# Performance work log

Hardware: AMD Instinct MI355X
Metric: run time of the kernel (lower is better)

The kernel has to match this reference:

```python
"""Hybrid decoder trunk: DEPTH layers with parallel head groups (causal multi-scale pooling mixer and RWKV-7 time mixing), a squared-ReLU MLP channel mixer and gated per-layer input embeddings.

Inputs:  x (BATCH, SEQ, D_MODEL) float32 residual stream; p (DEPTH, BATCH, SEQ, D_PLE) float32 per-layer embeddings; plus learned parameters stacked over layers.
Output:  (BATCH, SEQ, D_MODEL) after a final RMSNorm.
"""
import jax, jax.numpy as jnp
from jax import lax

D_MODEL = 2048
BATCH = 4
SEQ = 4096
DEPTH = 4

MIX_WIDTH = D_MODEL
POOL_WIDTH = MIX_WIDTH // 2
RWKV_WIDTH = MIX_WIDTH - POOL_WIDTH
POOL_WINDOWS = (2, 4, 8, 16)
N_POOL_GROUPS = len(POOL_WINDOWS)
POOL_GROUP = POOL_WIDTH // N_POOL_GROUPS
HEAD_SIZE = 64
N_RWKV_HEADS = RWKV_WIDTH // HEAD_SIZE
D_DECAY_LORA = 64
D_AAA_LORA = 64
D_MV_LORA = 32
D_GATE_LORA = 160
D_FF = 4 * D_MODEL
D_PLE = 256
NORM_EPS = 1e-6
GN_EPS = 64e-5
SHIFT_WIDTH = 3 * RWKV_WIDTH + D_DECAY_LORA + D_AAA_LORA + D_GATE_LORA
IN_WIDTH = POOL_WIDTH + SHIFT_WIDTH


def rms_norm(x, g):
    xf = x.astype(jnp.float32)
    y = xf * lax.rsqrt(jnp.mean(xf * xf, axis=-1, keepdims=True) + NORM_EPS)
    return (y * g.astype(jnp.float32)).astype(x.dtype)


def token_shift(z, mu):
    zf = z.astype(jnp.float32)
    z_prev = jnp.pad(zf, ((0, 0), (1, 0), (0, 0)))[:, :-1]
    return zf + (z_prev - zf) * mu.astype(jnp.float32)


def causal_multiscale_pool(u):
    B, T, _ = u.shape
    uf = u.astype(jnp.float32).reshape(B, T, N_POOL_GROUPS, POOL_GROUP)
    cs = jnp.cumsum(uf, axis=1)
    t = jnp.arange(T)
    outs = []
    for gi, win in enumerate(POOL_WINDOWS):
        c = cs[:, :, gi]
        lagged = jnp.pad(c, ((0, 0), (win, 0), (0, 0)))[:, :T]
        cnt = jnp.minimum(t + 1, win).astype(jnp.float32)[None, :, None]
        outs.append((c - lagged) / cnt - uf[:, :, gi])
    return jnp.stack(outs, axis=2)


def wkv7_scan(r, decay, k, v, a_vec, b_vec):
    B, T, H, N = r.shape
    xs = tuple(jnp.swapaxes(z, 0, 1) for z in (r, decay, k, v, a_vec, b_vec))

    def step(S, inp):
        r_t, w_t, k_t, v_t, a_t, b_t = inp
        sa = jnp.einsum('bhij,bhj->bhi', S, a_t)
        S = S * w_t[:, :, None, :] + sa[..., None] * b_t[:, :, None, :] + v_t[..., None] * k_t[:, :, None, :]
        y = jnp.einsum('bhij,bhj->bhi', S, r_t)
        return S, y

    S0 = jnp.zeros((B, H, N, N), jnp.float32)
    _, y = lax.scan(step, S0, xs)
    return jnp.swapaxes(y, 0, 1)


def rwkv7_time_mix(zr, zk, zv, zw, za, zg, zvr, v_first, w0, w_up, a0, a_up, g_up,
                   v0, v_up, k_k, k_a, r_k, gn_g, gn_b):
    f32 = jnp.float32
    B, T, _ = zr.shape
    H, N = N_RWKV_HEADS, HEAD_SIZE
    r = zr
    k = zk
    v = zv
    w = -jax.nn.softplus(-(w0.astype(f32) + jnp.tanh(zw) @ w_up.astype(f32))) - 0.5
    decay = jnp.exp(-jnp.exp(w))
    a = jax.nn.sigmoid(a0.astype(f32) + za @ a_up.astype(f32))
    g = jax.nn.sigmoid(zg) @ g_up.astype(f32)
    if zvr is None:
        v_first = v
    else:
        v = v + (v_first - v) * jax.nn.sigmoid(v0.astype(f32) + zvr @ v_up.astype(f32))
    hs = lambda z: z.reshape(B, T, H, N)
    kk = hs(k * k_k.astype(f32))
    kk = kk / jnp.maximum(jnp.linalg.norm(kk, axis=-1, keepdims=True), 1e-12)
    k = k * (1.0 + (a - 1.0) * k_a.astype(f32))
    r_h, k_h, v_h, a_h = hs(r), hs(k), hs(v), hs(a)
    y = wkv7_scan(r_h, hs(decay), k_h, v_h, -kk, kk * a_h)
    mu = jnp.mean(y, axis=-1, keepdims=True)
    var = jnp.mean(jnp.square(y - mu), axis=-1, keepdims=True)
    y = (y - mu) * lax.rsqrt(var + GN_EPS) * gn_g.astype(f32).reshape(H, N) + gn_b.astype(f32).reshape(H, N)
    y = y + jnp.sum(r_h * k_h * r_k.astype(f32), axis=-1, keepdims=True) * v_h
    return y.reshape(B, T, RWKV_WIDTH) * g, v_first


def setup_inputs(seed: int = 0) -> dict:
    key = jax.random.key(seed)
    ks = iter(jax.random.split(key, 40))
    f32 = jnp.float32

    def nrm(shape, scale):
        return jax.random.normal(next(ks), shape, f32) * scale

    def unif(shape, lo, hi):
        return jax.random.uniform(next(ks), shape, f32, minval=lo, maxval=hi)

    L, Lm1, D, R = DEPTH, DEPTH - 1, D_MODEL, RWKV_WIDTH
    return {
        "x": nrm((BATCH, SEQ, D), 1.0),
        "p": nrm((DEPTH, BATCH, SEQ, D_PLE), 1.0),
        "attn_norm": 1.0 + nrm((L, D), 0.02),
        "w_in": nrm((L, D, IN_WIDTH), D ** -0.5),
        "mu_shift": unif((L, SHIFT_WIDTH), 0.0, 1.0),
        "w_vres_dn": nrm((Lm1, D, D_MV_LORA), D ** -0.5),
        "mu_vres": unif((Lm1, D_MV_LORA), 0.0, 1.0),
        "v0": nrm((Lm1, R), 0.5),
        "v_up": nrm((Lm1, D_MV_LORA, R), D_MV_LORA ** -0.5),
        "pool_w": nrm((L, N_POOL_GROUPS, POOL_GROUP, POOL_GROUP), POOL_GROUP ** -0.5),
        "pool_scale": 0.5 + nrm((L, POOL_WIDTH), 0.1),
        "w0": unif((L, R), -4.0, 1.0),
        "w_up": nrm((L, D_DECAY_LORA, R), D_DECAY_LORA ** -0.5),
        "a0": nrm((L, R), 0.3),
        "a_up": nrm((L, D_AAA_LORA, R), D_AAA_LORA ** -0.5),
        "g_up": nrm((L, D_GATE_LORA, R), D_GATE_LORA ** -0.5),
        "k_k": 0.85 + nrm((L, R), 0.05),
        "k_a": 1.0 + nrm((L, R), 0.05),
        "r_k": nrm((L, N_RWKV_HEADS, HEAD_SIZE), 0.1),
        "gn_g": 1.0 + nrm((L, R), 0.02),
        "gn_b": nrm((L, R), 0.02),
        "w_out": nrm((L, MIX_WIDTH, D), MIX_WIDTH ** -0.5),
        "mlp_norm": 1.0 + nrm((L, D), 0.02),
        "w_ffn_up": nrm((L, D, D_FF), D ** -0.5),
        "w_ffn_down": nrm((L, D_FF, D), D_FF ** -0.5),
        "ple_norm": 1.0 + nrm((L, D), 0.02),
        "w_ple_gate": nrm((L, D, D), D ** -0.5),
        "w_ple_proj": nrm((L, D_PLE, D), D_PLE ** -0.5),
        "final_norm": 1.0 + nrm((D,), 0.02),
    }


def reference(x, p, attn_norm, w_in, mu_shift, w_vres_dn, mu_vres, v0, v_up, pool_w, pool_scale,
              w0, w_up, a0, a_up, g_up, k_k, k_a, r_k, gn_g, gn_b, w_out, mlp_norm, w_ffn_up,
              w_ffn_down, ple_norm, w_ple_gate, w_ple_proj, final_norm):
    B, T, _ = x.shape
    R = RWKV_WIDTH
    o_w = 3 * R
    o_a = o_w + D_DECAY_LORA
    o_g = o_a + D_AAA_LORA
    v_first = None
    for i in range(DEPTH):
        h = rms_norm(x, attn_norm[i])
        if i == 0:
            z = h @ w_in[0]
        else:
            z = h @ jnp.concatenate([w_in[i], w_vres_dn[i - 1]], axis=1)
        z_pool = z[..., :POOL_WIDTH]
        zs = token_shift(z[..., POOL_WIDTH:IN_WIDTH], mu_shift[i])
        zvr = None if i == 0 else token_shift(z[..., IN_WIDTH:], mu_vres[i - 1])

        d = causal_multiscale_pool(z_pool)
        pool_out = jnp.einsum('btgc,gcd->btgd', d, pool_w[i].astype(jnp.float32)).reshape(B, T, POOL_WIDTH)
        pool_out = pool_out * pool_scale[i].astype(jnp.float32)

        rwkv_out, v_first = rwkv7_time_mix(
            zs[..., :R], zs[..., R:2 * R], zs[..., 2 * R:o_w], zs[..., o_w:o_a], zs[..., o_a:o_g], zs[..., o_g:],
            zvr, v_first, w0[i], w_up[i], a0[i], a_up[i], g_up[i],
            None if i == 0 else v0[i - 1], None if i == 0 else v_up[i - 1],
            k_k[i], k_a[i], r_k[i], gn_g[i], gn_b[i])

        mix = jnp.concatenate([pool_out, rwkv_out], axis=-1).astype(x.dtype)
        x = x + mix @ w_out[i]

        h2 = rms_norm(x, mlp_norm[i])
        x = x + jnp.square(jax.nn.relu(h2 @ w_ffn_up[i])) @ w_ffn_down[i]

        gate = jax.nn.sigmoid(rms_norm(x, ple_norm[i]) @ w_ple_gate[i])
        x = x + gate * (p[i] @ w_ple_proj[i])
    return rms_norm(x, final_norm)
```

## Files before the change

### kernel.hip

```cpp
#include <hip/hip_runtime.h>
#include <hip/hip_cooperative_groups.h>
#include <cstdio>
#include <cstdint>
namespace cg = cooperative_groups;

#ifndef MK_PER_PHASE_LAUNCH
#define MK_PER_PHASE_LAUNCH 0
#endif

#ifndef PROBE_REP
#define PROBE_REP 0
#endif
#define LAS __attribute__((address_space(3)))
typedef unsigned short bf16_t;
typedef short bf16x8 __attribute__((ext_vector_type(8)));
typedef float f32x4 __attribute__((ext_vector_type(4)));
typedef float f32x8 __attribute__((ext_vector_type(8)));
typedef float f32x2 __attribute__((ext_vector_type(2)));
typedef unsigned v4u __attribute__((ext_vector_type(4)));
typedef unsigned v2u __attribute__((ext_vector_type(2)));

constexpr int BATCH = 4, SEQ = 4096, DM = 2048, DEPTH = 4, M = BATCH * SEQ;
constexpr int RW = 1024, HS = 64, NH = 16, DFF = 8192, DPLE = 256;
constexpr int INW = 4384, NZ = 4608, SHIFTW = 3360, KL = 384;
constexpr float NORM_EPS = 1e-6f, GN_EPS = 64e-5f;

constexpr size_t MiB = 1u << 20;
constexpr size_t WS_WIN = 1 * MiB, WS_WOUT = 73 * MiB, WS_WUP = 105 * MiB, WS_WDN = 233 * MiB, WS_WGATE = 361 * MiB, WS_WPROJ = 393 * MiB,
                 WS_WLORA = 397 * MiB, WS_WPOOL = 409 * MiB, WS_PB = 411 * MiB, WS_H = 443 * MiB, WS_MIX = 507 * MiB  ,
                 WS_DPOOL = 571 * MiB  , WS_ALORA = 603 * MiB, WS_VFIRST = 615 * MiB, WS_Z = 647 * MiB, WS_PLANES = 791 * MiB,
                 WS_U = 647 * MiB  , WS_END = 983 * MiB;
constexpr size_t PLANE = (size_t)M * RW;

constexpr int LDS_BYTES = 135168, BAR_LDS_OFF = 131072 + 256;

__device__ __forceinline__ unsigned cvt_pk_bf16(float lo, float hi) { unsigned r; asm volatile("v_cvt_pk_bf16_f32 %0, %1, %2" : "=v"(r) : "v"(lo), "v"(hi)); return r; }
__device__ __forceinline__ float bf2f(unsigned h) { return __uint_as_float(h << 16); }
__device__ __forceinline__ f32x8 up8(v4u p) {
    f32x8 r;
    r[0] = __uint_as_float(p.x << 16); r[1] = __uint_as_float(p.x & 0xffff0000u);
    r[2] = __uint_as_float(p.y << 16); r[3] = __uint_as_float(p.y & 0xffff0000u);
    r[4] = __uint_as_float(p.z << 16); r[5] = __uint_as_float(p.z & 0xffff0000u);
    r[6] = __uint_as_float(p.w << 16); r[7] = __uint_as_float(p.w & 0xffff0000u);
    return r;
}
__device__ __forceinline__ v4u pk8(f32x8 v) { v4u o; o.x = cvt_pk_bf16(v[0], v[1]); o.y = cvt_pk_bf16(v[2], v[3]); o.z = cvt_pk_bf16(v[4], v[5]); o.w = cvt_pk_bf16(v[6], v[7]); return o; }
__device__ __forceinline__ f32x8 ld8f(const float* p) { const f32x4 a = *(const f32x4*)p, b = *(const f32x4*)(p + 4); f32x8 r; r[0] = a[0]; r[1] = a[1]; r[2] = a[2]; r[3] = a[3]; r[4] = b[0]; r[5] = b[1]; r[6] = b[2]; r[7] = b[3]; return r; }
__device__ __forceinline__ float sigm(float x) { return __builtin_amdgcn_rcpf(1.0f + __expf(-x)); }
__device__ __forceinline__ float wave_sum(float v) {
#pragma unroll
    for (int o = 1; o < 64; o <<= 1) v += __shfl_xor(v, o);
    return v;
}
__device__ __forceinline__ float sum8(f32x8 v) { return ((v[0] + v[1]) + (v[2] + v[3])) + ((v[4] + v[5]) + (v[6] + v[7])); }
template <int CTRL> __device__ __forceinline__ float dpp1(float x) { const int xi = __builtin_bit_cast(int, x); return __builtin_bit_cast(float, __builtin_amdgcn_update_dpp(0, xi, CTRL, 0xF, 0xF, true)); }
template <int CTRL> __device__ __forceinline__ float dpp_mov(float x) { const int xi = __builtin_bit_cast(int, x); return __builtin_bit_cast(float, __builtin_amdgcn_update_dpp(xi, xi, CTRL, 0xF, 0xF, false)); }
__device__ __forceinline__ float allreduce16(float x) {
    x += dpp_mov<0x128>(x); x += dpp_mov<0x124>(x); x += dpp_mov<0x122>(x); x += dpp_mov<0x121>(x); return x;
}

namespace pg8 {
constexpr int BM = 256, BK = 64, HALF = 128, HTB = HALF * BK * 2, STAGE_BYTES = 8 * HTB, NXCD = 8, WGM = 8;
__host__ __device__ __forceinline__ int lds_byte(int r, int c) { const int st = (r >> 4) * 2 + (c >> 5), rr = r & 15, cc = c & 31, ob = rr * 64 + cc * 2; return st * 1024 + (ob ^ (((ob >> 9) & 1) << 5)); }
__host__ __device__ __forceinline__ void stage_rc(int b, int& R, int& C) { const int st = b / 1024, sb = b % 1024, swz = sb ^ (((sb >> 9) & 1) << 5); R = (st >> 1) * 16 + swz / 64; C = (st & 1) * 32 + (swz % 64) / 2; }
__host__ __device__ __forceinline__ int perm32(int rho) { const int n = rho >> 4, i = rho & 15; return 8 * (i >> 2) + 4 * n + (i & 3); }

struct Unit { int pm, pn; };

struct StaticOrder {
    int nM, nN, nwg, G, c;
    __device__ void init(int nM_, int nN_, int G_, int c_) { nM = nM_; nN = nN_; nwg = nM * nN; G = G_; c = c_; }
    __device__ bool next(int i, Unit& u) const {
        const long L = (long)i * G + c; if (L >= nwg) return false;
        int wgid = (int)L; { const int q = nwg / NXCD, r = nwg % NXCD, xcd = wgid % NXCD, off = wgid / NXCD; wgid = (xcd < r ? xcd * (q + 1) : r * (q + 1) + (xcd - r) * q) + off; }
        const int nig = WGM * nN, gid = wgid / nig, fm = gid * WGM, gsz = (nM - fm) < WGM ? (nM - fm) : WGM;
        u.pm = fm + ((wgid % nig) % gsz); u.pn = (wgid % nig) / gsz; return true;
    }
};

template <int MODE> struct EpiB {
    static constexpr bool PERM = true;
    bf16_t* O; int ldc; const float* c0; const float* c1; const float* c2; size_t plane;
    __device__ __forceinline__ void operator()(const f32x4 (&acc)[2][2][4][2], const Unit& u, int wr, int wc, int fr, int fq) const {
        const int row0 = u.pm * BM + wr * 64 + fr; int colt = u.pn * BM; bf16_t* base = O; int t = 0;
        if (MODE == 3) { t = colt >> 10; base += (size_t)t * plane; colt &= 1023; }
        const int col0 = colt + wc * 32 + 8 * fq;
        f32x4 cv[2][2];
#pragma unroll
        for (int bj = 0; bj < 2; ++bj)
#pragma unroll
            for (int n = 0; n < 2; ++n) {
                cv[bj][n] = (f32x4){0.f, 0.f, 0.f, 0.f};
                if (MODE == 2) cv[bj][n] = *(const f32x4*)(c0 + col0 + bj * HALF + 4 * n);
                if (MODE == 3) { const float* b = (t == 0) ? c0 : (t == 1) ? c1 : (t == 3) ? c2 : nullptr; if (b) cv[bj][n] = *(const f32x4*)(b + col0 + bj * HALF + 4 * n); }
            }
#pragma unroll
        for (int ai = 0; ai < 2; ++ai)
#pragma unroll
            for (int m = 0; m < 4; ++m) { bf16_t* rowp = base + (size_t)(row0 + ai * HALF + m * 16) * ldc + col0;
#pragma unroll
                for (int bj = 0; bj < 2; ++bj) { f32x4 v0 = acc[ai][bj][m][0], v1 = acc[ai][bj][m][1];
                    if (MODE == 1) {
#pragma unroll
                        for (int j = 0; j < 4; ++j) { const float a = fmaxf(v0[j], 0.f), b = fmaxf(v1[j], 0.f); v0[j] = a * a; v1[j] = b * b; } }
                    if (MODE == 2) { v0 = v0 * cv[bj][0]; v1 = v1 * cv[bj][1]; }
                    if (MODE == 3) { v0 = v0 + cv[bj][0]; v1 = v1 + cv[bj][1];
                        if (t == 0) {
#pragma unroll
                            for (int j = 0; j < 4; ++j) { v0[j] = -0.6065306597f * sigm(v0[j]); v1[j] = -0.6065306597f * sigm(v1[j]); } }
                        else if (t != 2) {
#pragma unroll
                            for (int j = 0; j < 4; ++j) { v0[j] = sigm(v0[j]); v1[j] = sigm(v1[j]); } }
                    }
                    v4u w; w.x = cvt_pk_bf16(v0[0], v0[1]); w.y = cvt_pk_bf16(v0[2], v0[3]); w.z = cvt_pk_bf16(v1[0], v1[1]); w.w = cvt_pk_bf16(v1[2], v1[3]);
                    *(v4u*)(rowp + bj * HALF) = w; } }
    }
};
template <bool GATE> struct EpiR {
    static constexpr bool PERM = false;
    static constexpr int RB = GATE ? 2 : 4;
    const float* base; float* out; const bf16_t* pp; int ldc;
    __device__ __forceinline__ void operator()(const f32x4 (&acc)[2][2][4][2], const Unit& u, int wr, int wc, int fr, int fq) const {
        const int row0 = u.pm * BM + wr * 64 + fr, col0 = u.pn * BM + wc * 32 + 4 * fq;
#pragma unroll
        for (int aim = 0; aim < 8 / RB; ++aim) { const int ai = (aim * RB) >> 2, m0 = (aim * RB) & 3;
            f32x4 bs[RB][2][2]; v2u q[RB][2][2];
#pragma unroll
            for (int mm = 0; mm < RB; ++mm) { const size_t off = (size_t)(row0 + ai * HALF + (m0 + mm) * 16) * ldc + col0;
#pragma unroll
                for (int bj = 0; bj < 2; ++bj)
#pragma unroll
                    for (int n = 0; n < 2; ++n) { bs[mm][bj][n] = *(const f32x4*)(base + off + bj * HALF + n * 16); if (GATE) q[mm][bj][n] = *(const v2u*)(pp + off + bj * HALF + n * 16); } }
#pragma unroll
            for (int mm = 0; mm < RB; ++mm) { const int m = m0 + mm; const size_t off = (size_t)(row0 + ai * HALF + m * 16) * ldc + col0;
#pragma unroll
                for (int bj = 0; bj < 2; ++bj)
#pragma unroll
                    for (int n = 0; n < 2; ++n) { f32x4 a = acc[ai][bj][m][n];
                        if (GATE) {
                            a[0] = sigm(a[0]) * __uint_as_float(q[mm][bj][n].x << 16); a[1] = sigm(a[1]) * __uint_as_float(q[mm][bj][n].x & 0xffff0000u);
                            a[2] = sigm(a[2]) * __uint_as_float(q[mm][bj][n].y << 16); a[3] = sigm(a[3]) * __uint_as_float(q[mm][bj][n].y & 0xffff0000u); }
                        *(f32x4*)(out + off + bj * HALF + n * 16) = bs[mm][bj][n] + a; } }
            asm volatile("" ::: "memory"); }
    }
};

struct Job { const bf16_t* A; const bf16_t* Bt; int lda, ldb, K, a_pn_step, nM, nN, mode;
             bf16_t* O; int ldc; const float* c0; const float* c1; const float* c2; const float* base; float* out; const bf16_t* pp; };
__device__ __forceinline__ void run_epi(const Job& J, const f32x4 (&acc)[2][2][4][2], const Unit& u, int wr, int wc, int fr, int fq) {
    switch (J.mode) {
    case 0: { EpiB<0> E{J.O, J.ldc, nullptr, nullptr, nullptr, 0}; E(acc, u, wr, wc, fr, fq); } break;
    case 1: { EpiB<1> E{J.O, J.ldc, nullptr, nullptr, nullptr, 0}; E(acc, u, wr, wc, fr, fq); } break;
    case 2: { EpiB<2> E{J.O, J.ldc, J.c0, nullptr, nullptr, 0}; E(acc, u, wr, wc, fr, fq); } break;
    case 3: { EpiB<3> E{J.O, J.ldc, J.c0, J.c1, J.c2, PLANE}; E(acc, u, wr, wc, fr, fq); } break;
    case 4: { EpiR<false> E{J.base, J.out, nullptr, J.ldc}; E(acc, u, wr, wc, fr, fq); } break;
    default: { EpiR<true> E{J.base, J.out, J.pp, J.ldc}; E(acc, u, wr, wc, fr, fq); } break;
    }
}
__device__ __forceinline__ void gemm_phase(LAS unsigned char* lds, const Job& J, const StaticOrder& S, const int tid) {
    const int wid = __builtin_amdgcn_readfirstlane(tid >> 6), lane = tid & 63, wr = wid >> 2, wc = wid & 3, fr = lane & 15, fq = lane >> 4;
    const int K = J.K, nt = K / BK;
    unsigned voffA[2], voffB[2];
#pragma unroll
    for (int i = 0; i < 2; ++i) { int R, C; stage_rc(tid * 16 + i * 8192, R, C); const int Rb = (J.mode < 4) ? ((R & ~31) + perm32(R & 31)) : R;
        voffA[i] = (unsigned)(R * J.lda + C) * 2u; voffB[i] = (unsigned)(Rb * J.ldb + C) * 2u; }
    const size_t kstep = (size_t)(BK * 2);
    const size_t hstepA = (size_t)HALF * J.lda * 2, hstepB = (size_t)HALF * J.ldb * 2;
    const size_t tstepA = 2 * hstepA, tstepB = 2 * hstepB;
    const unsigned ldsw = (unsigned)wid * 1024u;
    const int aoff = lds_byte(wr * 64 + fr, fq * 8), boff = lds_byte(wc * 32 + fr, fq * 8);
#define PG8_SA(b, h) (((b) * 2 + (h)) * HTB)
#define PG8_SB(b, h) ((4 + (b) * 2 + (h)) * HTB)
#define PG8_STAGE(bufoff, gbase, voff) do { _Pragma("unroll") for (int _i = 0; _i < 2; ++_i) \
        __builtin_amdgcn_global_load_lds((const unsigned*)((const char*)(gbase) + (voff)[_i]), (LAS unsigned*)(lds + (bufoff) + ldsw + _i * 8192), 16, 0, 0); } while (0)
#define PG8_LDA(dst, b, h) do { _Pragma("unroll") for (int m = 0; m < 4; ++m) _Pragma("unroll") for (int k = 0; k < 2; ++k) dst[m][k] = *(const LAS bf16x8*)(lds + PG8_SA(b, h) + aoff + m * 2048 + k * 1024); } while (0)
#define PG8_LDB(dst, b, h) do { _Pragma("unroll") for (int n = 0; n < 2; ++n) _Pragma("unroll") for (int k = 0; k < 2; ++k) dst[n][k] = *(const LAS bf16x8*)(lds + PG8_SB(b, h) + boff + n * 2048 + k * 1024); } while (0)
#define PG8_MMA(ai, bj, At, Bt) do { __builtin_amdgcn_s_setprio(1); _Pragma("unroll") for (int m = 0; m < 4; ++m) _Pragma("unroll") for (int n = 0; n < 2; ++n) _Pragma("unroll") for (int k = 0; k < 2; ++k) \
        acc[ai][bj][m][n] = __builtin_amdgcn_mfma_f32_16x16x32_bf16(Bt[n][k], At[m][k], acc[ai][bj][m][n], 0, 0, 0); __builtin_amdgcn_s_setprio(0); } while (0)
#define PG8_WAIT_V(n) asm volatile("s_waitcnt vmcnt(" #n ")" ::: "memory")
#define PG8_WAIT_L(n) asm volatile("s_waitcnt lgkmcnt(" #n ")" ::: "memory")
#define PG8_BAR __builtin_amdgcn_s_barrier()
#define PG8_SCHED __builtin_amdgcn_sched_barrier(0)
    Unit cur, nxt; int ui = 0;
    if (!S.next(0, cur)) return;
    f32x4 acc[2][2][4][2];
#pragma unroll
    for (int a = 0; a < 2; ++a)
#pragma unroll
        for (int b = 0; b < 2; ++b)
#pragma unroll
            for (int m = 0; m < 4; ++m)
#pragma unroll
                for (int n = 0; n < 2; ++n) acc[a][b][m][n] = (f32x4){0.f, 0.f, 0.f, 0.f};
    bf16x8 At[4][2], B0[2][2], B1[2][2];
    const char* cA = (const char*)J.A + (size_t)cur.pm * tstepA + (size_t)cur.pn * J.a_pn_step * 2; const char* cB = (const char*)J.Bt + (size_t)cur.pn * tstepB;
    PG8_STAGE(PG8_SB(0, 0), cB, voffB); PG8_STAGE(PG8_SB(0, 1), cB + hstepB, voffB); PG8_STAGE(PG8_SA(0, 0), cA, voffA); PG8_STAGE(PG8_SA(0, 1), cA + hstepA, voffA);
    if (wr == 1) PG8_BAR;
    PG8_WAIT_V(2); PG8_BAR;
    PG8_STAGE(PG8_SB(1, 0), cB + kstep, voffB); PG8_STAGE(PG8_SA(1, 0), cA + kstep, voffA); PG8_STAGE(PG8_SB(1, 1), cB + hstepB + kstep, voffB);
    PG8_WAIT_V(6); PG8_BAR;
    for (;;) {
        const bool has_next = S.next(ui + 1, nxt);
        const char* nA = has_next ? (const char*)J.A + (size_t)nxt.pm * tstepA + (size_t)nxt.pn * J.a_pn_step * 2 : cA; const char* nB = has_next ? (const char*)J.Bt + (size_t)nxt.pn * tstepB : cB;
        for (int t = 0; t < nt; t += 2) {
            const bool last = (t == nt - 2);
            const char* a1 = cA + (size_t)(t + 1) * kstep;
            const char* a2 = last ? nA : cA + (size_t)(t + 2) * kstep; const char* b2 = last ? nB : cB + (size_t)(t + 2) * kstep;
            const char* a3 = a2 + kstep; const char* b3 = b2 + kstep;
            PG8_LDB(B0, 0, 0); PG8_LDB(B1, 0, 1); PG8_SCHED; PG8_LDA(At, 0, 0); PG8_STAGE(PG8_SA(1, 1), a1 + hstepA, voffA);
            PG8_WAIT_V(8); PG8_WAIT_L(0); PG8_BAR; PG8_MMA(0, 0, At, B0); PG8_MMA(0, 1, At, B1); PG8_BAR; PG8_SCHED;
            PG8_LDA(At, 0, 1); PG8_STAGE(PG8_SB(0, 0), b2, voffB); PG8_STAGE(PG8_SB(0, 1), b2 + hstepB, voffB); PG8_STAGE(PG8_SA(0, 0), a2, voffA);
            PG8_WAIT_V(8); PG8_WAIT_L(0); PG8_BAR; PG8_MMA(1, 0, At, B0); PG8_MMA(1, 1, At, B1); PG8_BAR; PG8_SCHED;
            PG8_LDB(B0, 1, 0); PG8_LDB(B1, 1, 1); PG8_SCHED; PG8_LDA(At, 1, 0); PG8_STAGE(PG8_SA(0, 1), a2 + hstepA, voffA);
            PG8_WAIT_V(8); PG8_WAIT_L(0); PG8_BAR; PG8_MMA(0, 0, At, B0); PG8_MMA(0, 1, At, B1); PG8_BAR; PG8_SCHED;
            PG8_LDA(At, 1, 1); PG8_STAGE(PG8_SB(1, 0), b3, voffB); PG8_STAGE(PG8_SB(1, 1), b3 + hstepB, voffB); PG8_STAGE(PG8_SA(1, 0), a3, voffA);
            PG8_WAIT_V(8); PG8_WAIT_L(0); PG8_BAR; PG8_MMA(1, 0, At, B0); PG8_MMA(1, 1, At, B1); PG8_BAR; PG8_SCHED;
        }
        if (wr == 0) PG8_BAR;
        run_epi(J, acc, cur, wr, wc, fr, fq);
        if (!has_next) break;
#pragma unroll
        for (int a = 0; a < 2; ++a)
#pragma unroll
            for (int b = 0; b < 2; ++b)
#pragma unroll
                for (int m = 0; m < 4; ++m)
#pragma unroll
                    for (int n = 0; n < 2; ++n) acc[a][b][m][n] = (f32x4){0.f, 0.f, 0.f, 0.f};
        cur = nxt; cA = nA; cB = nB; ++ui;
        if (wr == 1) PG8_BAR;
    }
    PG8_WAIT_V(0);
    PG8_BAR;
#undef PG8_SA
#undef PG8_SB
#undef PG8_STAGE
#undef PG8_LDA
#undef PG8_LDB
#undef PG8_MMA
#undef PG8_WAIT_V
#undef PG8_WAIT_L
#undef PG8_BAR
#undef PG8_SCHED
}
}

struct Args { const float* in[29]; float* out; unsigned char* ws; int ph_lo, ph_hi; };
typedef const __attribute__((address_space(4))) Args* ArgsP;
enum { I_X = 0, I_P, I_ATTN_NORM, I_W_IN, I_MU_SHIFT, I_W_VRES_DN, I_MU_VRES, I_V0, I_V_UP, I_POOL_W, I_POOL_SCALE, I_W0, I_W_UP, I_A0, I_A_UP, I_G_UP,
       I_K_K, I_K_A, I_R_K, I_GN_G, I_GN_B, I_W_OUT, I_MLP_NORM, I_W_FFN_UP, I_W_FFN_DOWN, I_PLE_NORM, I_W_PLE_GATE, I_W_PLE_PROJ, I_FINAL_NORM };

__device__ __forceinline__ void p0_transpose_item(const float* W, int N, bf16_t* WT, int ldd, int row_off, LAS float* scr, int item, int nblk, int lane) {
    const int kb = item / nblk, nb = item % nblk, k0 = 64 * kb, n0 = 32 * nb;
#pragma unroll 8
    for (int i = 0; i < 32; ++i) { const int kk = 2 * i + (lane >> 5); scr[kk * 33 + (lane & 31)] = W[(size_t)(k0 + kk) * N + n0 + (lane & 31)]; }
    asm volatile("s_waitcnt lgkmcnt(0)" ::: "memory");
    const int c = lane & 7;
#pragma unroll
    for (int j = 0; j < 4; ++j) { const int n = (lane >> 3) + 8 * j; const LAS float* s = scr + (8 * c) * 33 + n;
        v4u o; o.x = cvt_pk_bf16(s[0 * 33], s[1 * 33]); o.y = cvt_pk_bf16(s[2 * 33], s[3 * 33]); o.z = cvt_pk_bf16(s[4 * 33], s[5 * 33]); o.w = cvt_pk_bf16(s[6 * 33], s[7 * 33]);
        *(v4u*)(WT + (size_t)(row_off + n0 + n) * ldd + k0 + 8 * c) = o; }
    asm volatile("s_waitcnt lgkmcnt(0)" ::: "memory");
}
__device__ __forceinline__ void cvt_job(const float* W, int K, int N, bf16_t* WT, int ldd, int row_off, LAS float* scr, int gw, int NW, int lane) {
    const int nblk = N / 32, nit = (K / 64) * nblk;
    for (int it = gw; it < nit; it += NW) p0_transpose_item(W, N, WT, ldd, row_off, scr, it, nblk, lane);
}
__device__ __forceinline__ void phase_convert(ArgsP a, LAS unsigned char* lds, const int tid, const int bx) {
    const int lane = tid & 63, wave = tid >> 6, G = gridDim.x;
    const int gw = bx * 8 + wave, NW = G * 8; const size_t gt = (size_t)bx * 512 + tid, NT = (size_t)G * 512;
    LAS float* scr = (LAS float*)(lds + wave * 8448);
    unsigned char* ws = a->ws;
    for (int l = 0; l < DEPTH; ++l) {
        bf16_t* win = (bf16_t*)(ws + WS_WIN) + (size_t)l * NZ * DM;
        cvt_job(a->in[I_W_IN] + (size_t)l * DM * INW, DM, INW, win, DM, 0, scr, gw, NW, lane);
        if (l > 0) cvt_job(a->in[I_W_VRES_DN] + (size_t)(l - 1) * DM * 32, DM, 32, win, DM, INW, scr, gw, NW, lane);
        { const int r0 = (l == 0) ? INW : INW + 32; const size_t n16 = (size_t)(NZ - r0) * DM / 8; v4u* z = (v4u*)(win + (size_t)r0 * DM);
          for (size_t i = gt; i < n16; i += NT) z[i] = (v4u){0u, 0u, 0u, 0u}; }
        cvt_job(a->in[I_W_OUT] + (size_t)l * DM * DM, DM, DM, (bf16_t*)(ws + WS_WOUT) + (size_t)l * DM * DM, DM, 0, scr, gw, NW, lane);
        cvt_job(a->in[I_W_FFN_UP] + (size_t)l * DM * DFF, DM, DFF, (bf16_t*)(ws + WS_WUP) + (size_t)l * DFF * DM, DM, 0, scr, gw, NW, lane);
        cvt_job(a->in[I_W_FFN_DOWN] + (size_t)l * DFF * DM, DFF, DM, (bf16_t*)(ws + WS_WDN) + (size_t)l * DM * DFF, DFF, 0, scr, gw, NW, lane);
        cvt_job(a->in[I_W_PLE_GATE] + (size_t)l * DM * DM, DM, DM, (bf16_t*)(ws + WS_WGATE) + (size_t)l * DM * DM, DM, 0, scr, gw, NW, lane);
        cvt_job(a->in[I_W_PLE_PROJ] + (size_t)l * DPLE * DM, DPLE, DM, (bf16_t*)(ws + WS_WPROJ) + (size_t)l * DM * DPLE, DPLE, 0, scr, gw, NW, lane);
        for (int gi = 0; gi < 4; ++gi)
            cvt_job(a->in[I_POOL_W] + ((size_t)l * 4 + gi) * 256 * 256, 256, 256, (bf16_t*)(ws + WS_WPOOL) + (size_t)l * 1024 * 256, 256, gi * 256, scr, gw, NW, lane);
        { bf16_t* wl = (bf16_t*)(ws + WS_WLORA) + (size_t)l * 4096 * KL;
          const float* wu = a->in[I_W_UP] + (size_t)l * 64 * RW; const float* au = a->in[I_A_UP] + (size_t)l * 64 * RW; const float* gu = a->in[I_G_UP] + (size_t)l * 160 * RW;
          const float* vu = a->in[I_V_UP] + (size_t)(l > 0 ? l - 1 : 0) * 32 * RW;
          for (size_t idx = gt; idx < (size_t)4096 * KL; idx += NT) { const int n = (int)(idx / KL), k = (int)(idx % KL), t = n >> 10, col = n & 1023; float v = 0.f;
              if (t == 0) { if (k < 64) v = wu[(size_t)k * RW + col]; }
              else if (t == 1) { if (k >= 64 && k < 128) v = au[(size_t)(k - 64) * RW + col]; }
              else if (t == 2) { if (k >= 128 && k < 288) v = gu[(size_t)(k - 128) * RW + col]; }
              else { if (l > 0 && k >= 288 && k < 320) v = vu[(size_t)(k - 288) * RW + col]; }
              wl[idx] = (bf16_t)(cvt_pk_bf16(v, 0.f) & 0xffffu); } }
    }
    { const float* p = a->in[I_P]; bf16_t* pb = (bf16_t*)(ws + WS_PB); const size_t n8 = (size_t)DEPTH * M * DPLE / 8;
      for (size_t i = gt; i < n8; i += NT) { const f32x8 v = ld8f(p + i * 8); *(v4u*)(pb + i * 8) = pk8(v); } }
}

__device__ __forceinline__ void phase_norm(const float* x, const float* g, bf16_t* H, float* outf, const int tid, const int bx) {
    const bool F32OUT = (outf != nullptr);
    const int lane = tid & 63, wave = tid >> 6; const int gw = bx * 8 + wave, NW = gridDim.x * 8;
    f32x4 gv[8];
#pragma unroll
    for (int j = 0; j < 8; ++j) gv[j] = ((const f32x4*)g)[lane + 64 * j];
    for (int row = gw; row < M; row += NW) {
        const f32x4* xr = (const f32x4*)(x + (size_t)row * DM) + lane;
        f32x4 v[8]; float s = 0.f;
#pragma unroll
        for (int j = 0; j < 8; ++j) { v[j] = xr[64 * j]; s += (v[j][0] * v[j][0] + v[j][1] * v[j][1]) + (v[j][2] * v[j][2] + v[j][3] * v[j][3]); }
        s = wave_sum(s);
        const float rs = rsqrtf(s * (1.0f / DM) + NORM_EPS);
#pragma unroll
        for (int j = 0; j < 8; ++j) { const f32x4 o = v[j] * rs * gv[j];
            if (F32OUT) ((f32x4*)(outf + (size_t)row * DM))[lane + 64 * j] = o;
            else { v2u w; w.x = cvt_pk_bf16(o[0], o[1]); w.y = cvt_pk_bf16(o[2], o[3]); ((v2u*)(H + (size_t)row * DM))[lane + 64 * j] = w; } }
    }
}

template <int WIN> __device__ __forceinline__ v4u pool_diff(const bf16_t* zp, int tpos) {
    const f32x8 u = up8(*(const v4u*)zp);
    v4u raw[WIN - 1];
#pragma unroll
    for (int q = 1; q < WIN; ++q) raw[q - 1] = *(const v4u*)(zp - (size_t)((q <= tpos) ? q : 0) * NZ);
    f32x8 s = u;
#pragma unroll
    for (int q = 1; q < WIN; ++q) { const float msk = (q <= tpos) ? 1.0f : 0.0f; s = s + up8(raw[q - 1]) * msk; }
    const int cnt = (tpos + 1 < WIN) ? tpos + 1 : WIN;
    return pk8(s * (1.0f / (float)cnt) - u);
}
__device__ __forceinline__ void phase_prepa(ArgsP a, int l, const int tid, const int bx) {
    const int G = gridDim.x;
    const bf16_t* Z = (const bf16_t*)(a->ws + WS_Z); bf16_t* DP = (bf16_t*)(a->ws + WS_DPOOL); bf16_t* AL = (bf16_t*)(a->ws + WS_ALORA);
    const float* mus = a->in[I_MU_SHIFT] + (size_t)l * SHIFTW; const float* muv = a->in[I_MU_VRES] + (size_t)(l > 0 ? l - 1 : 0) * 32;
    const int wave = __builtin_amdgcn_readfirstlane(tid >> 6), lane = tid & 63;
    const int gi = wave & 3, prow = (wave >> 2) * 2 + (lane >> 5), pcol = gi * 256 + 8 * (lane & 31);
    const int arow = tid / 48, acol = 8 * (tid % 48);
    for (int unit = bx; unit < M / 4; unit += G) {
        { const int row = unit * 4 + prow, tpos = row & (SEQ - 1);
          const bf16_t* zp = Z + (size_t)row * NZ + pcol; v4u d;
          if (gi == 0) d = pool_diff<2>(zp, tpos); else if (gi == 1) d = pool_diff<4>(zp, tpos); else if (gi == 2) d = pool_diff<8>(zp, tpos); else d = pool_diff<16>(zp, tpos);
          *(v4u*)(DP + (size_t)row * RW + pcol) = d; }
        if (tid < 192) {
            const int row = unit * 4 + arow, tpos = row & (SEQ - 1), c = acol; f32x8 o;
#pragma unroll
            for (int j = 0; j < 8; ++j) o[j] = 0.f;
            if (c < 288 || (c < 320 && l > 0)) {
                const bf16_t* zp = Z + (size_t)row * NZ + 4096 + c;
                const f32x8 zc = up8(*(const v4u*)zp); f32x8 zq;
                if (tpos > 0) zq = up8(*(const v4u*)(zp - NZ)); else {
#pragma unroll
                    for (int j = 0; j < 8; ++j) zq[j] = 0.f; }
                const f32x8 mu = (c < 288) ? ld8f(mus + 3072 + c) : ld8f(muv + (c - 288));
                const f32x8 zs = zc + (zq - zc) * mu;
                if (c < 64) {
#pragma unroll
                    for (int j = 0; j < 8; ++j) o[j] = 1.0f - 2.0f * __builtin_amdgcn_rcpf(1.0f + __expf(2.0f * zs[j])); }
                else if (c >= 128 && c < 288) {
#pragma unroll
                    for (int j = 0; j < 8; ++j) o[j] = sigm(zs[j]); }
                else o = zs;
            }
            *(v4u*)(AL + (size_t)row * KL + c) = pk8(o);
        }
    }
}

constexpr int TC = 32, STEPB = 1344, BUFB = TC * STEPB, YBB = TC * 16 * 4;
struct ScanRaw { v4u zr, zrp, zk, zkp, zv, zvp, ld, aa, vg, vf; };
__device__ __forceinline__ void scan_unit(ArgsP a, int l, int u, LAS unsigned char* lds, const int tid) {
    const int wave = __builtin_amdgcn_readfirstlane(tid >> 6), lane = tid & 63;
    const int bh = u >> 2, rg = u & 3, b = bh >> 4, h = bh & 15;
    const bool hasv = l > 0;
    constexpr int NC = SEQ / TC;
    const size_t rowbase = (size_t)b * SEQ;
    if (wave < 4) {
        const int rowl = 4 * wave + (lane >> 4), j = lane & 15;
        f32x2 s01 = {0.f, 0.f}, s23 = {0.f, 0.f};
        for (int c = 0; c < NC; ++c) {
            __syncthreads();
            const LAS unsigned char* buf = lds + (c & 1) * BUFB + 16 * j;
            const LAS unsigned char* vb = lds + (c & 1) * BUFB + 1280 + 4 * rowl;
            LAS float* yb = (LAS float*)(lds + 2 * BUFB + (c & 1) * YBB) + rowl + (15 - j) * 16;
            f32x4 R[3], W[3], K[3], A[3], B[3]; float V[3];
#define SC_LD(sl, tl) do { R[sl] = *(const LAS f32x4*)(buf + (tl) * STEPB); W[sl] = *(const LAS f32x4*)(buf + (tl) * STEPB + 256); K[sl] = *(const LAS f32x4*)(buf + (tl) * STEPB + 512); \
                A[sl] = *(const LAS f32x4*)(buf + (tl) * STEPB + 768); B[sl] = *(const LAS f32x4*)(buf + (tl) * STEPB + 1024); V[sl] = *(const LAS float*)(vb + (tl) * STEPB); } while (0)
            SC_LD(0, 0); SC_LD(1, 1);
            float yprev = 0.f, ysel = 0.f;
#pragma unroll
            for (int i = 0; i < TC; ++i) {
                const int sl = i % 3;
                if (i + 2 < TC) SC_LD((i + 2) % 3, i + 2);
                const f32x2 vv = {V[sl], V[sl]};
                f32x2 pp = s01 * (f32x2){A[sl][0], A[sl][1]}; pp = s23 * (f32x2){A[sl][2], A[sl][3]} + pp;
                float p = pp[0] + pp[1];
                f32x2 t01 = vv * (f32x2){K[sl][0], K[sl][1]}, t23 = vv * (f32x2){K[sl][2], K[sl][3]};
                t01 = s01 * (f32x2){W[sl][0], W[sl][1]} + t01; t23 = s23 * (f32x2){W[sl][2], W[sl][3]} + t23;
                if (i > 0) {
                    p += dpp1<0x128>(p); yprev += dpp1<0x128>(yprev);
                    p += dpp1<0x124>(p); yprev += dpp1<0x124>(yprev);
                    p += dpp1<0x122>(p); yprev += dpp1<0x122>(yprev);
                    p += dpp1<0x121>(p); yprev += dpp1<0x121>(yprev);
                    ysel = __builtin_bit_cast(float, __builtin_amdgcn_update_dpp(__builtin_bit_cast(int, yprev), __builtin_bit_cast(int, ysel), 0x111, 0xF, 0xF, false));
                    if ((i & 15) == 0) yb[((i >> 4) - 1) * 256] = ysel;
                } else {
                    p += dpp1<0x128>(p); p += dpp1<0x124>(p); p += dpp1<0x122>(p); p += dpp1<0x121>(p);
                }
                const f32x2 pv = {p, p};
                s01 = pv * (f32x2){B[sl][0], B[sl][1]} + t01; s23 = pv * (f32x2){B[sl][2], B[sl][3]} + t23;
                f32x2 yy = s01 * (f32x2){R[sl][0], R[sl][1]}; yy = s23 * (f32x2){R[sl][2], R[sl][3]} + yy;
                yprev = yy[0] + yy[1];
            }
            yprev += dpp1<0x128>(yprev); yprev += dpp1<0x124>(yprev); yprev += dpp1<0x122>(yprev); yprev += dpp1<0x121>(yprev);
            ysel = __builtin_bit_cast(float, __builtin_amdgcn_update_dpp(__builtin_bit_cast(int, yprev), __builtin_bit_cast(int, ysel), 0x111, 0xF, 0xF, false));
            yb[(TC / 16 - 1) * 256] = ysel;
#undef SC_LD
        }
        __syncthreads();
    } else {
        const int ltid = tid - 256, tl = ltid >> 3, cgp = ltid & 7;
        const int col0 = h * HS + 8 * cgp;
        const bf16_t* Z = (const bf16_t*)(a->ws + WS_Z); const bf16_t* PL = (const bf16_t*)(a->ws + WS_PLANES); const bf16_t* VF = (const bf16_t*)(a->ws + WS_VFIRST);
        bf16_t* Y = (bf16_t*)(a->ws + WS_DPOOL);
        const float* mus = a->in[I_MU_SHIFT] + (size_t)l * SHIFTW;
        const f32x8 mur = ld8f(mus + col0), muk = ld8f(mus + 1024 + col0), muv = ld8f(mus + 2048 + col0);
        const f32x8 kkc = ld8f(a->in[I_K_K] + (size_t)l * RW + col0), kac = ld8f(a->in[I_K_A] + (size_t)l * RW + col0);
        const bool vmine = (cgp >> 1) == rg;
#define SCAN_LOAD(R, cc) do { const int t_ = (cc) * TC + tl; const size_t row_ = rowbase + t_; const size_t rowp_ = (t_ > 0) ? row_ - 1 : row_; \
            const bf16_t* z_ = Z + row_ * NZ + col0; const bf16_t* zq_ = Z + rowp_ * NZ + col0; \
            R.zr = *(const v4u*)(z_ + 1024); R.zk = *(const v4u*)(z_ + 2048); R.zv = *(const v4u*)(z_ + 3072); \
            R.zrp = *(const v4u*)(zq_ + 1024); R.zkp = *(const v4u*)(zq_ + 2048); R.zvp = *(const v4u*)(zq_ + 3072); \
            R.ld = *(const v4u*)(PL + row_ * RW + col0); R.aa = *(const v4u*)(PL + PLANE + row_ * RW + col0); \
            if (hasv) { R.vg = *(const v4u*)(PL + 3 * PLANE + row_ * RW + col0); R.vf = *(const v4u*)(VF + row_ * RW + col0); } else { R.vg = R.ld; R.vf = R.ld; } } while (0)
#define SCAN_FLUSH(cc) do { const LAS float* yb_ = (const LAS float*)(lds + 2 * BUFB + ((cc) & 1) * YBB) + tl * 16 + 2 * cgp; \
            const unsigned w_ = cvt_pk_bf16(yb_[0], yb_[1]); *(unsigned*)(Y + (rowbase + (size_t)(cc) * TC + tl) * RW + h * HS + 16 * rg + 2 * cgp) = w_; } while (0)
        ScanRaw nx; SCAN_LOAD(nx, 0);
        for (int c = 0; c < NC; ++c) {
            const ScanRaw cu = nx;
            if (c + 1 < NC) SCAN_LOAD(nx, c + 1);
            const int t = c * TC + tl;
            const f32x8 zr = up8(cu.zr), zk = up8(cu.zk), zv = up8(cu.zv);
            f32x8 zrp = up8(cu.zrp), zkp = up8(cu.zkp), zvp = up8(cu.zvp);
            if (t == 0) {
#pragma unroll
                for (int q = 0; q < 8; ++q) { zrp[q] = 0.f; zkp[q] = 0.f; zvp[q] = 0.f; } }
            const f32x8 r = zr + (zrp - zr) * mur, k = zk + (zkp - zk) * muk; f32x8 v = zv + (zvp - zv) * muv;
            const f32x8 ld = up8(cu.ld), av = up8(cu.aa);
            if (hasv) v = v + (up8(cu.vf) - v) * up8(cu.vg);
            const f32x8 kk = k * kkc;
            float n2 = sum8(kk * kk); n2 += __shfl_xor(n2, 1); n2 += __shfl_xor(n2, 2); n2 += __shfl_xor(n2, 4);
            const float inv = 1.0f / fmaxf(sqrtf(n2), 1e-12f);
            const f32x8 kkn = kk * inv;
            const f32x8 kadj = k * (1.0f + (av - 1.0f) * kac);
            f32x8 dec;
#pragma unroll
            for (int q = 0; q < 8; ++q) dec[q] = __expf(ld[q]);
            const f32x8 avec = -kkn, bvec = kkn * av;
            LAS unsigned char* dst = lds + (c & 1) * BUFB + tl * STEPB + cgp * 32;
#define ST8(off, val) do { *(LAS f32x4*)(dst + (off)) = (f32x4){val[0], val[1], val[2], val[3]}; *(LAS f32x4*)(dst + (off) + 16) = (f32x4){val[4], val[5], val[6], val[7]}; } while (0)
            ST8(0, r); ST8(256, dec); ST8(512, kadj); ST8(768, avec); ST8(1024, bvec);
            if (vmine) { LAS unsigned char* dv = lds + (c & 1) * BUFB + tl * STEPB + 1280 + (cgp & 1) * 32;
                *(LAS f32x4*)(dv) = (f32x4){v[0], v[1], v[2], v[3]}; *(LAS f32x4*)(dv + 16) = (f32x4){v[4], v[5], v[6], v[7]}; }
#undef ST8
            if (c >= 2) SCAN_FLUSH(c - 2);
            __syncthreads();
        }
        __syncthreads();
        SCAN_FLUSH(NC - 2); SCAN_FLUSH(NC - 1);
#undef SCAN_LOAD
#undef SCAN_FLUSH
    }
    __syncthreads();
}

__device__ __forceinline__ void phase_post(ArgsP a, int l, const int tid, const int bx) {
    const int lane = tid & 63, wave = tid >> 6; const int gw = bx * 8 + wave, NW = gridDim.x * 8;
    const bf16_t* Z = (const bf16_t*)(a->ws + WS_Z); const bf16_t* PL = (const bf16_t*)(a->ws + WS_PLANES); bf16_t* VF = (bf16_t*)(a->ws + WS_VFIRST);
    const bf16_t* Y = (const bf16_t*)(a->ws + WS_DPOOL); bf16_t* MIX = (bf16_t*)(a->ws + WS_MIX);
    const float* mus = a->in[I_MU_SHIFT] + (size_t)l * SHIFTW;
    const bool hasv = l > 0;
    for (int it = gw; it < M * 2; it += NW) {
        const int row = it >> 1, h = (it & 1) * 8 + (lane >> 3), col = h * HS + 8 * (lane & 7), tpos = row & (SEQ - 1);
        const bf16_t* z = Z + (size_t)row * NZ + col; const bf16_t* zq = (tpos > 0) ? z - NZ : z;
        const f32x8 zr = up8(*(const v4u*)(z + 1024)), zk = up8(*(const v4u*)(z + 2048)), zv = up8(*(const v4u*)(z + 3072));
        f32x8 zrp = up8(*(const v4u*)(zq + 1024)), zkp = up8(*(const v4u*)(zq + 2048)), zvp = up8(*(const v4u*)(zq + 3072));
        if (tpos == 0) {
#pragma unroll
            for (int q = 0; q < 8; ++q) { zrp[q] = 0.f; zkp[q] = 0.f; zvp[q] = 0.f; } }
        const f32x8 r = zr + (zrp - zr) * ld8f(mus + col), k = zk + (zkp - zk) * ld8f(mus + 1024 + col); f32x8 v = zv + (zvp - zv) * ld8f(mus + 2048 + col);
        const size_t po = (size_t)row * RW + col;
        const f32x8 av = up8(*(const v4u*)(PL + PLANE + po)), gg = up8(*(const v4u*)(PL + 2 * PLANE + po));
        if (hasv) v = v + (up8(*(const v4u*)(VF + po)) - v) * up8(*(const v4u*)(PL + 3 * PLANE + po));
        else *(v4u*)(VF + po) = pk8(v);
        const f32x8 kadj = k * (1.0f + (av - 1.0f) * ld8f(a->in[I_K_A] + (size_t)l * RW + col));
        float bonus = sum8(r * kadj * ld8f(a->in[I_R_K] + (size_t)l * RW + col));
        bonus += __shfl_xor(bonus, 1); bonus += __shfl_xor(bonus, 2); bonus += __shfl_xor(bonus, 4);
        const f32x8 y = up8(*(const v4u*)(Y + po));
        float sm = sum8(y); sm += __shfl_xor(sm, 1); sm += __shfl_xor(sm, 2); sm += __shfl_xor(sm, 4);
        const float mean = sm * (1.0f / 64.0f);
        const f32x8 d = y - mean;
        float vs = sum8(d * d); vs += __shfl_xor(vs, 1); vs += __shfl_xor(vs, 2); vs += __shfl_xor(vs, 4);
        const float rstd = rsqrtf(vs * (1.0f / 64.0f) + GN_EPS);
        const f32x8 o = (d * rstd * ld8f(a->in[I_GN_G] + (size_t)l * RW + col) + ld8f(a->in[I_GN_B] + (size_t)l * RW + col) + bonus * v) * gg;
        *(v4u*)(MIX + (size_t)row * DM + 1024 + col) = pk8(o);
    }
}

#define XB_TMO      128
#define XB_XCNT(j)  (256  + 64 * (j))
#define XB_XSUB(j)  (1280 + 64 * (j))
#define XB_XGEN(j)  (2304 + 64 * (j))
#define XB_TOP      3328
#define XB_TOPGEN   3392
#define XCD_BAR_WORDS 3456
#define XB_SPIN_CAP (1u << 18)

__device__ __forceinline__ unsigned xb_ld(unsigned* p)              { return __hip_atomic_load(p, __ATOMIC_RELAXED, __HIP_MEMORY_SCOPE_AGENT); }
__device__ __forceinline__ unsigned xb_add(unsigned* p, unsigned v) { return __hip_atomic_fetch_add(p, v, __ATOMIC_RELAXED, __HIP_MEMORY_SCOPE_AGENT); }
__device__ __forceinline__ unsigned xb_xcc_id() { return (unsigned)__builtin_amdgcn_s_getreg((3 << 11) | 20) & 0xFu; }
#define XB_SPIN(cond, bar) do { unsigned _sp = 0; while (cond) { __builtin_amdgcn_s_sleep(1); \
    if ((++_sp & 255u) == 0u) { if (xb_ld(&(bar)[XB_TMO])) break; if (_sp > XB_SPIN_CAP) { atomicAdd(&(bar)[XB_TMO], 1u); break; } } } } while (0)

struct XcdBarrier {
    unsigned* bar; unsigned x;
    volatile LAS unsigned* st;
};

__device__ __forceinline__ XcdBarrier xcd_barrier_post(unsigned* bar, volatile LAS unsigned* st) {
    XcdBarrier b; b.bar = bar; b.x = xb_xcc_id(); b.st = st;
    if (threadIdx.x == 0) (void)xb_add(&bar[XB_XCNT(b.x)], 1u);
    return b;
}
__device__ __forceinline__ void xcd_barrier_complete(unsigned* bar, unsigned x, unsigned& nloc, unsigned& nx) {
    const unsigned G = gridDim.x * gridDim.y * gridDim.z;
    unsigned sum, cnt, mine, sp = 0u;
    for (;;) {
        sum = 0u; cnt = 0u; mine = 0u;
#pragma unroll
        for (unsigned j = 0; j < 16; ++j) { const unsigned c = xb_ld(&bar[XB_XCNT(j)]); sum += c; cnt += (c > 0u) ? 1u : 0u; mine = (j == x) ? c : mine; }
        if (sum == G) break;
        __builtin_amdgcn_s_sleep(1);
        if ((++sp & 255u) == 0u) { if (xb_ld(&bar[XB_TMO])) break; if (sp > XB_SPIN_CAP) { atomicAdd(&bar[XB_TMO], 1u); break; } }
    }
    nloc = mine > 0u ? mine : 1u; nx = cnt > 0u ? cnt : 1u;
}

__device__ __forceinline__ void xcd_barrier(const XcdBarrier& b) {
    asm volatile("s_waitcnt vmcnt(0)" ::: "memory");
    __syncthreads();
    if (threadIdx.x == 0) {
        unsigned* bar = b.bar;
        __builtin_amdgcn_s_waitcnt(0);
        unsigned nloc = b.st[0], nx = b.st[1];
        if (nloc == 0u) { xcd_barrier_complete(bar, b.x, nloc, nx); b.st[0] = nloc; b.st[1] = nx; }
        const unsigned old = xb_add(&bar[XB_XSUB(b.x)], 1u);
        const unsigned gen = old / nloc;
        if (old + 1u == (gen + 1u) * nloc) {
            __builtin_amdgcn_fence(__ATOMIC_RELEASE, "agent");
            asm volatile("s_waitcnt vmcnt(0)" ::: "memory");
            const unsigned og = xb_add(&bar[XB_TOP], 1u);
            const unsigned tg = og / nx;
            if (og + 1u == (tg + 1u) * nx) xb_add(&bar[XB_TOPGEN], 1u);
            else XB_SPIN(xb_ld(&bar[XB_TOPGEN]) == tg, bar);
            __builtin_amdgcn_fence(__ATOMIC_ACQUIRE, "agent");
            xb_add(&bar[XB_XGEN(b.x)], 1u);
            asm volatile("s_waitcnt vmcnt(0)" ::: "memory");
        } else {
            XB_SPIN(xb_ld(&bar[XB_XGEN(b.x)]) == gen, bar);
            __builtin_amdgcn_fence(__ATOMIC_ACQUIRE, "agent");
            asm volatile("s_waitcnt vmcnt(0)" ::: "memory");
        }
    }
    __syncthreads();
}


constexpr int N_PHASES = 2 + 12 * DEPTH;
__device__ __forceinline__ bool make_job(ArgsP a, int l, int s, int q, pg8::Job& J) {
    unsigned char* ws = a->ws; float* X = a->out;
    bf16_t* H = (bf16_t*)(ws + WS_H); bf16_t* MIX = (bf16_t*)(ws + WS_MIX); bf16_t* PP = (bf16_t*)(ws + WS_MIX);
    J.a_pn_step = 0; J.nM = M / 256; J.O = nullptr; J.ldc = DM; J.c0 = nullptr; J.c1 = nullptr; J.c2 = nullptr; J.base = nullptr; J.out = nullptr; J.pp = nullptr;
    if (s == 1 && q == 0) { J.A = H; J.Bt = (const bf16_t*)(ws + WS_WIN) + (size_t)l * NZ * DM; J.lda = DM; J.ldb = DM; J.K = DM; J.nN = NZ / 256; J.mode = 0; J.O = (bf16_t*)(ws + WS_Z); J.ldc = NZ; return true; }
    if (s == 3 && q == 0) { J.A = (const bf16_t*)(ws + WS_ALORA); J.Bt = (const bf16_t*)(ws + WS_WLORA) + (size_t)l * 4096 * KL; J.lda = KL; J.ldb = KL; J.K = KL; J.nN = 16; J.mode = 3; J.O = (bf16_t*)(ws + WS_PLANES); J.ldc = RW;
                            J.c0 = a->in[I_W0] + (size_t)l * RW; J.c1 = a->in[I_A0] + (size_t)l * RW; J.c2 = (l > 0) ? a->in[I_V0] + (size_t)(l - 1) * RW : nullptr; return true; }
    if (s == 3 && q == 1) { J.A = (const bf16_t*)(ws + WS_DPOOL); J.Bt = (const bf16_t*)(ws + WS_WPOOL) + (size_t)l * 1024 * 256; J.lda = RW; J.ldb = 256; J.K = 256; J.a_pn_step = 256; J.nN = 4; J.mode = 2; J.O = MIX; J.ldc = DM;
                            J.c0 = a->in[I_POOL_SCALE] + (size_t)l * 1024; return true; }
    if (s == 6 && q == 0) { J.A = MIX; J.Bt = (const bf16_t*)(ws + WS_WOUT) + (size_t)l * DM * DM; J.lda = DM; J.ldb = DM; J.K = DM; J.nN = DM / 256; J.mode = 4; J.base = (l == 0) ? a->in[I_X] : X; J.out = X; return true; }
    if (s == 8 && q == 0) { J.A = H; J.Bt = (const bf16_t*)(ws + WS_WUP) + (size_t)l * DFF * DM; J.lda = DM; J.ldb = DM; J.K = DM; J.nN = DFF / 256; J.mode = 1; J.O = (bf16_t*)(ws + WS_U); J.ldc = DFF; return true; }
    if (s == 8 && q == 1) { J.A = (const bf16_t*)(ws + WS_PB) + (size_t)l * M * DPLE; J.Bt = (const bf16_t*)(ws + WS_WPROJ) + (size_t)l * DM * DPLE; J.lda = DPLE; J.ldb = DPLE; J.K = DPLE; J.nN = DM / 256; J.mode = 0; J.O = PP; J.ldc = DM; return true; }
    if (s == 9 && q == 0) { J.A = (const bf16_t*)(ws + WS_U); J.Bt = (const bf16_t*)(ws + WS_WDN) + (size_t)l * DM * DFF; J.lda = DFF; J.ldb = DFF; J.K = DFF; J.nN = DM / 256; J.mode = 4; J.base = X; J.out = X; return true; }
    if (s == 11 && q == 0) { J.A = H; J.Bt = (const bf16_t*)(ws + WS_WGATE) + (size_t)l * DM * DM; J.lda = DM; J.ldb = DM; J.K = DM; J.nN = DM / 256; J.mode = 5; J.base = X; J.out = X; J.pp = PP; return true; }
    return false;
}
__global__ void __launch_bounds__(512, 2) fwd_megakernel(Args a_byval) {
    ArgsP a = (ArgsP)__builtin_amdgcn_kernarg_segment_ptr();
    extern __shared__ __attribute__((aligned(16))) unsigned char lds_raw[];
    LAS unsigned char* lds = (LAS unsigned char*)lds_raw;
    cg::grid_group grid = cg::this_grid();
    const int G = gridDim.x;
    if (threadIdx.x < 16) ((LAS unsigned*)(lds + BAR_LDS_OFF))[threadIdx.x] = 0u;
    __syncthreads();
    XcdBarrier xbar = xcd_barrier_post((unsigned*)a->ws, (volatile LAS unsigned*)(lds + BAR_LDS_OFF));
    const int ph_lo = a->ph_lo, ph_hi = a->ph_hi;
    for (int ph = ph_lo; ph < ph_hi; ++ph) {
        if (ph > ph_lo) { if (ph == ph_lo + 1) grid.sync(); else xcd_barrier(xbar); }
        asm volatile("" : "+s"(a) :: "memory");
        int tid = threadIdx.x, bx = blockIdx.x; asm volatile("" : "+v"(tid), "+s"(bx));
        float* X = a->out;
        const bool fin = (ph == N_PHASES - 1);
        const int l = (fin || ph == 0) ? 0 : (ph - 1) / 12, s = (ph == 0) ? 13 : fin ? 12 : (ph - 1) % 12;
        int nrep = 1;
        if (PROBE_REP & 1) { if (s == 4) nrep = 2; }
        if (PROBE_REP & 2) { if (s == 1 || s == 3 || s == 8) nrep = 2; }
        if (PROBE_REP & 4) { if (s == 0 || s == 7 || s == 10 || s == 2 || s == 5) nrep = 2; }
        if (PROBE_REP & 8) { if (s == 13) nrep = 2; }
        if (PROBE_REP & 16) { if (ph > ph_lo) xcd_barrier(xbar); }
        for (int rep = 0; rep < nrep; ++rep) {
        if (rep) __syncthreads();
        asm volatile("" : "+v"(tid), "+s"(bx), "+s"(a) :: "memory");
        if (s == 13) { phase_convert(a, lds, tid, bx); }
        else if (s == 0 || s == 7 || s == 10 || s == 12) {
            const float* xs = (s == 0 && l == 0) ? a->in[I_X] : X;
            const float* gp = (s == 0) ? a->in[I_ATTN_NORM] + (size_t)l * DM : (s == 7) ? a->in[I_MLP_NORM] + (size_t)l * DM : (s == 10) ? a->in[I_PLE_NORM] + (size_t)l * DM : a->in[I_FINAL_NORM];
            phase_norm(xs, gp, (bf16_t*)(a->ws + WS_H), fin ? X : nullptr, tid, bx);
        } else if (s == 2) { phase_prepa(a, l, tid, bx); }
        else if (s == 4) { const int vcu = (G % 8 == 0) ? (bx % 8) * (G / 8) + bx / 8 : bx; for (int u = vcu; u < 256; u += G) scan_unit(a, l, u, lds, tid); }
        else if (s == 5) { phase_post(a, l, tid, bx); }
        else {
            for (int q = 0; q < 2; ++q) { pg8::Job J; if (!make_job(a, l, s, q, J)) break;
                pg8::StaticOrder S; S.init(J.nM, J.nN, G, bx); pg8::gemm_phase(lds, J, S, tid); }
            if (PROBE_REP & 128) { if (s == 6 || s == 9 || s == 11) { pg8::Job J; make_job(a, l, s, 0, J); J.mode = 0; J.O = (bf16_t*)(a->ws + (size_t)919 * MiB); J.ldc = DM; __syncthreads();
                pg8::StaticOrder S; S.init(J.nM, J.nN, G, bx); pg8::gemm_phase(lds, J, S, tid); } }
        }
        }
    }
}

extern "C" void kernel_launch(void* const* d_in, const int* in_sizes, int n_in, void* d_out, int out_size, void* d_ws, size_t ws_size, hipStream_t stream) {
    static int grid = 0;
    if (grid == 0) {
        if (n_in != 29 || in_sizes[0] != M * DM || out_size != M * DM || ws_size < WS_END) {
            fprintf(stderr, "kernel_launch: unexpected shapes: n_in %d in0 %d out %d ws %zu (need %zu); nothing launched\n", n_in, n_in > 0 ? in_sizes[0] : -1, out_size, ws_size, (size_t)WS_END); grid = -1; return; }
        int dev = 0, cus = 0, per_cu = 0;
        if (hipGetDevice(&dev) != hipSuccess || hipDeviceGetAttribute(&cus, hipDeviceAttributeMultiprocessorCount, dev) != hipSuccess) { fprintf(stderr, "kernel_launch: device query failed\n"); grid = -1; return; }
        if (hipFuncSetAttribute((const void*)fwd_megakernel, hipFuncAttributeMaxDynamicSharedMemorySize, LDS_BYTES) != hipSuccess) { fprintf(stderr, "kernel_launch: hipFuncSetAttribute failed\n"); grid = -1; return; }
        if (hipOccupancyMaxActiveBlocksPerMultiprocessor(&per_cu, (const void*)fwd_megakernel, 512, LDS_BYTES) != hipSuccess || per_cu < 1) {
            fprintf(stderr, "kernel_launch: occupancy query says %d blocks/CU; using 1\n", per_cu); per_cu = 1; }
        (void)hipGetLastError();
        grid = cus * 1;
        if (grid > 256) grid = 256;
    }
    if (grid < 0) return;
    Args a{};
    for (int i = 0; i < 29; ++i) a.in[i] = (const float*)d_in[i];
    a.out = (float*)d_out; a.ws = (unsigned char*)d_ws;
    if (hipMemsetAsync(d_ws, 0, 65536, stream) != hipSuccess) { fprintf(stderr, "kernel_launch: memset of barrier words failed\n"); return; }
#if MK_PER_PHASE_LAUNCH
    for (int ph = 0; ph < N_PHASES; ++ph) {
        a.ph_lo = ph; a.ph_hi = ph + 1;
        hipLaunchKernelGGL(fwd_megakernel, dim3(grid), dim3(512), LDS_BYTES, stream, a);
    }
#else
    a.ph_lo = 0; a.ph_hi = N_PHASES;
    void* args[] = {&a};
    hipError_t e = hipLaunchCooperativeKernel((const void*)fwd_megakernel, dim3(grid), dim3(512), args, LDS_BYTES, stream);
    if (e != hipSuccess) fprintf(stderr, "cooperative launch failed: %s (grid %d)\n", hipGetErrorString(e), grid);
#endif
}
```

Measured before the change: 9.523 ms.

## Fold RMSNorm into GEMM epilogues with atomic row sum-of-squares and bf16 residual

Removes the separate RMSNorm phases and drops the per-layer phase count from 12 to 9. The norm gains are folded into the bf16 weight transposes. Residual-producing GEMM epilogues now accumulate per-row sums of squares into fixed-point u64 atomics, and the next GEMM's epilogue applies the rsqrt scale. The residual stream is also kept in bf16 (ping-pong buffers) instead of fp32, which cuts residual read/write traffic and grid barriers. The cost is lower residual precision, plus atomic contention and quantization error in the sum of squares.

Measured after the change: 9.054 ms. 1.05x faster.

```diff
diff --git a/kernel.hip b/kernel.hip
--- a/kernel.hip
+++ b/kernel.hip
@@ -8,8 +8,8 @@
 #define MK_PER_PHASE_LAUNCH 0
 #endif
 
-#ifndef PROBE_REP
-#define PROBE_REP 0
+#ifndef PROBE_DUP
+#define PROBE_DUP 0
 #endif
 #define LAS __attribute__((address_space(3)))
 typedef unsigned short bf16_t;
@@ -29,7 +29,9 @@
 constexpr size_t WS_WIN = 1 * MiB, WS_WOUT = 73 * MiB, WS_WUP = 105 * MiB, WS_WDN = 233 * MiB, WS_WGATE = 361 * MiB, WS_WPROJ = 393 * MiB,
                  WS_WLORA = 397 * MiB, WS_WPOOL = 409 * MiB, WS_PB = 411 * MiB, WS_H = 443 * MiB, WS_MIX = 507 * MiB  ,
                  WS_DPOOL = 571 * MiB  , WS_ALORA = 603 * MiB, WS_VFIRST = 615 * MiB, WS_Z = 647 * MiB, WS_PLANES = 791 * MiB,
-                 WS_U = 647 * MiB  , WS_END = 983 * MiB;
+                 WS_U = 647 * MiB  , WS_XQ = 919 * MiB, WS_SS = 983 * MiB  , WS_END = 985 * MiB;
+typedef unsigned long long u64;
+constexpr float SS_SCALE = 1048576.0f, SS_INV = 1.0f / (1048576.0f * 2048.0f);
 constexpr size_t PLANE = (size_t)M * RW;
 
 constexpr int LDS_BYTES = 135168, BAR_LDS_OFF = 131072 + 256;
@@ -80,7 +82,7 @@
 
 template <int MODE> struct EpiB {
     static constexpr bool PERM = true;
-    bf16_t* O; int ldc; const float* c0; const float* c1; const float* c2; size_t plane;
+    bf16_t* O; int ldc; const float* c0; const float* c1; const float* c2; size_t plane; const u64* ss;
     __device__ __forceinline__ void operator()(const f32x4 (&acc)[2][2][4][2], const Unit& u, int wr, int wc, int fr, int fq) const {
         const int row0 = u.pm * BM + wr * 64 + fr; int colt = u.pn * BM; bf16_t* base = O; int t = 0;
         if (MODE == 3) { t = colt >> 10; base += (size_t)t * plane; colt &= 1023; }
@@ -94,12 +96,19 @@
                 if (MODE == 2) cv[bj][n] = *(const f32x4*)(c0 + col0 + bj * HALF + 4 * n);
                 if (MODE == 3) { const float* b = (t == 0) ? c0 : (t == 1) ? c1 : (t == 3) ? c2 : nullptr; if (b) cv[bj][n] = *(const f32x4*)(b + col0 + bj * HALF + 4 * n); }
             }
+        float rsv[2][4];
 #pragma unroll
         for (int ai = 0; ai < 2; ++ai)
 #pragma unroll
+            for (int m = 0; m < 4; ++m) { rsv[ai][m] = 1.0f; if (MODE < 2) { if (ss) rsv[ai][m] = rsqrtf((float)ss[row0 + ai * HALF + m * 16] * SS_INV + NORM_EPS); } }
+#pragma unroll
+        for (int ai = 0; ai < 2; ++ai)
+#pragma unroll
             for (int m = 0; m < 4; ++m) { bf16_t* rowp = base + (size_t)(row0 + ai * HALF + m * 16) * ldc + col0;
+                const float rs = rsv[ai][m];
 #pragma unroll
                 for (int bj = 0; bj < 2; ++bj) { f32x4 v0 = acc[ai][bj][m][0], v1 = acc[ai][bj][m][1];
+                    if (MODE < 2) { v0 = v0 * rs; v1 = v1 * rs; }
                     if (MODE == 1) {
 #pragma unroll
                         for (int j = 0; j < 4; ++j) { const float a = fmaxf(v0[j], 0.f), b = fmaxf(v1[j], 0.f); v0[j] = a * a; v1[j] = b * b; } }
@@ -116,45 +125,54 @@
                     *(v4u*)(rowp + bj * HALF) = w; } }
     }
 };
-template <bool GATE> struct EpiR {
-    static constexpr bool PERM = false;
+template <bool GATE> struct EpiX {
     static constexpr int RB = GATE ? 2 : 4;
-    const float* base; float* out; const bf16_t* pp; int ldc;
+    const bf16_t* base; bf16_t* out; const bf16_t* pp; int ldc; const u64* ss_in; u64* ss_out;
     __device__ __forceinline__ void operator()(const f32x4 (&acc)[2][2][4][2], const Unit& u, int wr, int wc, int fr, int fq) const {
-        const int row0 = u.pm * BM + wr * 64 + fr, col0 = u.pn * BM + wc * 32 + 4 * fq;
+        const int row0 = u.pm * BM + wr * 64 + fr, col0 = u.pn * BM + wc * 32 + 8 * fq;
+        float rsv[2][4];
+#pragma unroll
+        for (int ai = 0; ai < 2; ++ai)
+#pragma unroll
+            for (int m = 0; m < 4; ++m) { rsv[ai][m] = 1.0f; if (GATE) rsv[ai][m] = rsqrtf((float)ss_in[row0 + ai * HALF + m * 16] * SS_INV + NORM_EPS); }
 #pragma unroll
         for (int aim = 0; aim < 8 / RB; ++aim) { const int ai = (aim * RB) >> 2, m0 = (aim * RB) & 3;
-            f32x4 bs[RB][2][2]; v2u q[RB][2][2];
+            v4u bs[RB][2], q[RB][2];
 #pragma unroll
             for (int mm = 0; mm < RB; ++mm) { const size_t off = (size_t)(row0 + ai * HALF + (m0 + mm) * 16) * ldc + col0;
 #pragma unroll
-                for (int bj = 0; bj < 2; ++bj)
-#pragma unroll
-                    for (int n = 0; n < 2; ++n) { bs[mm][bj][n] = *(const f32x4*)(base + off + bj * HALF + n * 16); if (GATE) q[mm][bj][n] = *(const v2u*)(pp + off + bj * HALF + n * 16); } }
-#pragma unroll
-            for (int mm = 0; mm < RB; ++mm) { const int m = m0 + mm; const size_t off = (size_t)(row0 + ai * HALF + m * 16) * ldc + col0;
-#pragma unroll
-                for (int bj = 0; bj < 2; ++bj)
-#pragma unroll
-                    for (int n = 0; n < 2; ++n) { f32x4 a = acc[ai][bj][m][n];
-                        if (GATE) {
-                            a[0] = sigm(a[0]) * __uint_as_float(q[mm][bj][n].x << 16); a[1] = sigm(a[1]) * __uint_as_float(q[mm][bj][n].x & 0xffff0000u);
-                            a[2] = sigm(a[2]) * __uint_as_float(q[mm][bj][n].y << 16); a[3] = sigm(a[3]) * __uint_as_float(q[mm][bj][n].y & 0xffff0000u); }
-                        *(f32x4*)(out + off + bj * HALF + n * 16) = bs[mm][bj][n] + a; } }
+                for (int bj = 0; bj < 2; ++bj) { bs[mm][bj] = *(const v4u*)(base + off + bj * HALF); if (GATE) q[mm][bj] = *(const v4u*)(pp + off + bj * HALF); } }
+#pragma unroll
+            for (int mm = 0; mm < RB; ++mm) { const int m = m0 + mm, row = row0 + ai * HALF + m * 16; const size_t off = (size_t)row * ldc + col0; const float rs = rsv[ai][m];
+                float sq = 0.f;
+#pragma unroll
+                for (int bj = 0; bj < 2; ++bj) { const f32x8 b = up8(bs[mm][bj]); f32x4 a0 = acc[ai][bj][m][0], a1 = acc[ai][bj][m][1];
+                    if (GATE) { const f32x8 qf = up8(q[mm][bj]); a0 = a0 * rs; a1 = a1 * rs;
+#pragma unroll
+                        for (int j = 0; j < 4; ++j) { a0[j] = sigm(a0[j]) * qf[j]; a1[j] = sigm(a1[j]) * qf[4 + j]; } }
+                    f32x8 x;
+#pragma unroll
+                    for (int j = 0; j < 4; ++j) { x[j] = b[j] + a0[j]; x[4 + j] = b[4 + j] + a1[j]; }
+                    const v4u w = pk8(x);
+                    *(v4u*)(out + off + bj * HALF) = w;
+                    const f32x8 xr = up8(w); sq += sum8(xr * xr); }
+                sq += __shfl_xor(sq, 16); sq += __shfl_xor(sq, 32);
+                if (fq == 0) __hip_atomic_fetch_add(ss_out + row, (u64)(sq * SS_SCALE), __ATOMIC_RELAXED, __HIP_MEMORY_SCOPE_AGENT); }
             asm volatile("" ::: "memory"); }
     }
 };
 
 struct Job { const bf16_t* A; const bf16_t* Bt; int lda, ldb, K, a_pn_step, nM, nN, mode;
-             bf16_t* O; int ldc; const float* c0; const float* c1; const float* c2; const float* base; float* out; const bf16_t* pp; };
+             bf16_t* O; int ldc; const float* c0; const float* c1; const float* c2; const bf16_t* base; bf16_t* out; const bf16_t* pp;
+             const u64* ss_in; u64* ss_out; };
 __device__ __forceinline__ void run_epi(const Job& J, const f32x4 (&acc)[2][2][4][2], const Unit& u, int wr, int wc, int fr, int fq) {
     switch (J.mode) {
-    case 0: { EpiB<0> E{J.O, J.ldc, nullptr, nullptr, nullptr, 0}; E(acc, u, wr, wc, fr, fq); } break;
-    case 1: { EpiB<1> E{J.O, J.ldc, nullptr, nullptr, nullptr, 0}; E(acc, u, wr, wc, fr, fq); } break;
-    case 2: { EpiB<2> E{J.O, J.ldc, J.c0, nullptr, nullptr, 0}; E(acc, u, wr, wc, fr, fq); } break;
-    case 3: { EpiB<3> E{J.O, J.ldc, J.c0, J.c1, J.c2, PLANE}; E(acc, u, wr, wc, fr, fq); } break;
-    case 4: { EpiR<false> E{J.base, J.out, nullptr, J.ldc}; E(acc, u, wr, wc, fr, fq); } break;
-    default: { EpiR<true> E{J.base, J.out, J.pp, J.ldc}; E(acc, u, wr, wc, fr, fq); } break;
+    case 0: { EpiB<0> E{J.O, J.ldc, nullptr, nullptr, nullptr, 0, J.ss_in}; E(acc, u, wr, wc, fr, fq); } break;
+    case 1: { EpiB<1> E{J.O, J.ldc, nullptr, nullptr, nullptr, 0, J.ss_in}; E(acc, u, wr, wc, fr, fq); } break;
+    case 2: { EpiB<2> E{J.O, J.ldc, J.c0, nullptr, nullptr, 0, nullptr}; E(acc, u, wr, wc, fr, fq); } break;
+    case 3: { EpiB<3> E{J.O, J.ldc, J.c0, J.c1, J.c2, PLANE, nullptr}; E(acc, u, wr, wc, fr, fq); } break;
+    case 4: { EpiX<false> E{J.base, J.out, nullptr, J.ldc, nullptr, J.ss_out}; E(acc, u, wr, wc, fr, fq); } break;
+    default: { EpiX<true> E{J.base, J.out, J.pp, J.ldc, J.ss_in, J.ss_out}; E(acc, u, wr, wc, fr, fq); } break;
     }
 }
 __device__ __forceinline__ void gemm_phase(LAS unsigned char* lds, const Job& J, const StaticOrder& S, const int tid) {
@@ -162,7 +180,7 @@
     const int K = J.K, nt = K / BK;
     unsigned voffA[2], voffB[2];
 #pragma unroll
-    for (int i = 0; i < 2; ++i) { int R, C; stage_rc(tid * 16 + i * 8192, R, C); const int Rb = (J.mode < 4) ? ((R & ~31) + perm32(R & 31)) : R;
+    for (int i = 0; i < 2; ++i) { int R, C; stage_rc(tid * 16 + i * 8192, R, C); const int Rb = (R & ~31) + perm32(R & 31);
         voffA[i] = (unsigned)(R * J.lda + C) * 2u; voffB[i] = (unsigned)(Rb * J.ldb + C) * 2u; }
     const size_t kstep = (size_t)(BK * 2);
     const size_t hstepA = (size_t)HALF * J.lda * 2, hstepB = (size_t)HALF * J.ldb * 2;
@@ -250,21 +268,23 @@
 enum { I_X = 0, I_P, I_ATTN_NORM, I_W_IN, I_MU_SHIFT, I_W_VRES_DN, I_MU_VRES, I_V0, I_V_UP, I_POOL_W, I_POOL_SCALE, I_W0, I_W_UP, I_A0, I_A_UP, I_G_UP,
        I_K_K, I_K_A, I_R_K, I_GN_G, I_GN_B, I_W_OUT, I_MLP_NORM, I_W_FFN_UP, I_W_FFN_DOWN, I_PLE_NORM, I_W_PLE_GATE, I_W_PLE_PROJ, I_FINAL_NORM };
 
-__device__ __forceinline__ void p0_transpose_item(const float* W, int N, bf16_t* WT, int ldd, int row_off, LAS float* scr, int item, int nblk, int lane) {
+__device__ __forceinline__ void p0_transpose_item(const float* W, int N, bf16_t* WT, int ldd, int row_off, LAS float* scr, int item, int nblk, int lane, const float* gs) {
     const int kb = item / nblk, nb = item % nblk, k0 = 64 * kb, n0 = 32 * nb;
+    const int c = lane & 7;
+    f32x4 g0 = {1.f, 1.f, 1.f, 1.f}, g1 = {1.f, 1.f, 1.f, 1.f};
+    if (gs) { g0 = *(const f32x4*)(gs + k0 + 8 * c); g1 = *(const f32x4*)(gs + k0 + 8 * c + 4); }
 #pragma unroll 8
     for (int i = 0; i < 32; ++i) { const int kk = 2 * i + (lane >> 5); scr[kk * 33 + (lane & 31)] = W[(size_t)(k0 + kk) * N + n0 + (lane & 31)]; }
     asm volatile("s_waitcnt lgkmcnt(0)" ::: "memory");
-    const int c = lane & 7;
 #pragma unroll
     for (int j = 0; j < 4; ++j) { const int n = (lane >> 3) + 8 * j; const LAS float* s = scr + (8 * c) * 33 + n;
-        v4u o; o.x = cvt_pk_bf16(s[0 * 33], s[1 * 33]); o.y = cvt_pk_bf16(s[2 * 33], s[3 * 33]); o.z = cvt_pk_bf16(s[4 * 33], s[5 * 33]); o.w = cvt_pk_bf16(s[6 * 33], s[7 * 33]);
+        v4u o; o.x = cvt_pk_bf16(s[0 * 33] * g0[0], s[1 * 33] * g0[1]); o.y = cvt_pk_bf16(s[2 * 33] * g0[2], s[3 * 33] * g0[3]); o.z = cvt_pk_bf16(s[4 * 33] * g1[0], s[5 * 33] * g1[1]); o.w = cvt_pk_bf16(s[6 * 33] * g1[2], s[7 * 33] * g1[3]);
         *(v4u*)(WT + (size_t)(row_off + n0 + n) * ldd + k0 + 8 * c) = o; }
     asm volatile("s_waitcnt lgkmcnt(0)" ::: "memory");
 }
-__device__ __forceinline__ void cvt_job(const float* W, int K, int N, bf16_t* WT, int ldd, int row_off, LAS float* scr, int gw, int NW, int lane) {
+__device__ __forceinline__ void cvt_job(const float* W, int K, int N, bf16_t* WT, int ldd, int row_off, LAS float* scr, int gw, int NW, int lane, const float* gs = nullptr) {
     const int nblk = N / 32, nit = (K / 64) * nblk;
-    for (int it = gw; it < nit; it += NW) p0_transpose_item(W, N, WT, ldd, row_off, scr, it, nblk, lane);
+    for (int it = gw; it < nit; it += NW) p0_transpose_item(W, N, WT, ldd, row_off, scr, it, nblk, lane, gs);
 }
 __device__ __forceinline__ void phase_convert(ArgsP a, LAS unsigned char* lds, const int tid, const int bx) {
     const int lane = tid & 63, wave = tid >> 6, G = gridDim.x;
@@ -273,14 +293,14 @@
     unsigned char* ws = a->ws;
     for (int l = 0; l < DEPTH; ++l) {
         bf16_t* win = (bf16_t*)(ws + WS_WIN) + (size_t)l * NZ * DM;
-        cvt_job(a->in[I_W_IN] + (size_t)l * DM * INW, DM, INW, win, DM, 0, scr, gw, NW, lane);
-        if (l > 0) cvt_job(a->in[I_W_VRES_DN] + (size_t)(l - 1) * DM * 32, DM, 32, win, DM, INW, scr, gw, NW, lane);
+        cvt_job(a->in[I_W_IN] + (size_t)l * DM * INW, DM, INW, win, DM, 0, scr, gw, NW, lane, a->in[I_ATTN_NORM] + (size_t)l * DM);
+        if (l > 0) cvt_job(a->in[I_W_VRES_DN] + (size_t)(l - 1) * DM * 32, DM, 32, win, DM, INW, scr, gw, NW, lane, a->in[I_ATTN_NORM] + (size_t)l * DM);
         { const int r0 = (l == 0) ? INW : INW + 32; const size_t n16 = (size_t)(NZ - r0) * DM / 8; v4u* z = (v4u*)(win + (size_t)r0 * DM);
           for (size_t i = gt; i < n16; i += NT) z[i] = (v4u){0u, 0u, 0u, 0u}; }
         cvt_job(a->in[I_W_OUT] + (size_t)l * DM * DM, DM, DM, (bf16_t*)(ws + WS_WOUT) + (size_t)l * DM * DM, DM, 0, scr, gw, NW, lane);
-        cvt_job(a->in[I_W_FFN_UP] + (size_t)l * DM * DFF, DM, DFF, (bf16_t*)(ws + WS_WUP) + (size_t)l * DFF * DM, DM, 0, scr, gw, NW, lane);
+        cvt_job(a->in[I_W_FFN_UP] + (size_t)l * DM * DFF, DM, DFF, (bf16_t*)(ws + WS_WUP) + (size_t)l * DFF * DM, DM, 0, scr, gw, NW, lane, a->in[I_MLP_NORM] + (size_t)l * DM);
         cvt_job(a->in[I_W_FFN_DOWN] + (size_t)l * DFF * DM, DFF, DM, (bf16_t*)(ws + WS_WDN) + (size_t)l * DM * DFF, DFF, 0, scr, gw, NW, lane);
-        cvt_job(a->in[I_W_PLE_GATE] + (size_t)l * DM * DM, DM, DM, (bf16_t*)(ws + WS_WGATE) + (size_t)l * DM * DM, DM, 0, scr, gw, NW, lane);
+        cvt_job(a->in[I_W_PLE_GATE] + (size_t)l * DM * DM, DM, DM, (bf16_t*)(ws + WS_WGATE) + (size_t)l * DM * DM, DM, 0, scr, gw, NW, lane, a->in[I_PLE_NORM] + (size_t)l * DM);
         cvt_job(a->in[I_W_PLE_PROJ] + (size_t)l * DPLE * DM, DPLE, DM, (bf16_t*)(ws + WS_WPROJ) + (size_t)l * DM * DPLE, DPLE, 0, scr, gw, NW, lane);
         for (int gi = 0; gi < 4; ++gi)
             cvt_job(a->in[I_POOL_W] + ((size_t)l * 4 + gi) * 256 * 256, 256, 256, (bf16_t*)(ws + WS_WPOOL) + (size_t)l * 1024 * 256, 256, gi * 256, scr, gw, NW, lane);
@@ -294,28 +314,16 @@
               else { if (l > 0 && k >= 288 && k < 320) v = vu[(size_t)(k - 288) * RW + col]; }
               wl[idx] = (bf16_t)(cvt_pk_bf16(v, 0.f) & 0xffffu); } }
     }
+    { u64* SS = (u64*)(ws + WS_SS); bf16_t* XP = (bf16_t*)(ws + WS_H); const float* x = a->in[I_X];
+      for (size_t i = gt; i < (size_t)12 * M; i += NT) SS[M + i] = 0ull;
+      for (int row = gw; row < M; row += NW) {
+          const f32x4* xr = (const f32x4*)(x + (size_t)row * DM) + lane; float s = 0.f;
+#pragma unroll
+          for (int j = 0; j < 8; ++j) { const f32x4 v = xr[64 * j]; s += (v[0] * v[0] + v[1] * v[1]) + (v[2] * v[2] + v[3] * v[3]);
+              v2u w; w.x = cvt_pk_bf16(v[0], v[1]); w.y = cvt_pk_bf16(v[2], v[3]); ((v2u*)(XP + (size_t)row * DM))[lane + 64 * j] = w; }
+          s = wave_sum(s); if (lane == 0) SS[row] = (u64)(s * SS_SCALE); } }
     { const float* p = a->in[I_P]; bf16_t* pb = (bf16_t*)(ws + WS_PB); const size_t n8 = (size_t)DEPTH * M * DPLE / 8;
       for (size_t i = gt; i < n8; i += NT) { const f32x8 v = ld8f(p + i * 8); *(v4u*)(pb + i * 8) = pk8(v); } }
-}
-
-__device__ __forceinline__ void phase_norm(const float* x, const float* g, bf16_t* H, float* outf, const int tid, const int bx) {
-    const bool F32OUT = (outf != nullptr);
-    const int lane = tid & 63, wave = tid >> 6; const int gw = bx * 8 + wave, NW = gridDim.x * 8;
-    f32x4 gv[8];
-#pragma unroll
-    for (int j = 0; j < 8; ++j) gv[j] = ((const f32x4*)g)[lane + 64 * j];
-    for (int row = gw; row < M; row += NW) {
-        const f32x4* xr = (const f32x4*)(x + (size_t)row * DM) + lane;
-        f32x4 v[8]; float s = 0.f;
-#pragma unroll
-        for (int j = 0; j < 8; ++j) { v[j] = xr[64 * j]; s += (v[j][0] * v[j][0] + v[j][1] * v[j][1]) + (v[j][2] * v[j][2] + v[j][3] * v[j][3]); }
-        s = wave_sum(s);
-        const float rs = rsqrtf(s * (1.0f / DM) + NORM_EPS);
-#pragma unroll
-        for (int j = 0; j < 8; ++j) { const f32x4 o = v[j] * rs * gv[j];
-            if (F32OUT) ((f32x4*)(outf + (size_t)row * DM))[lane + 64 * j] = o;
-            else { v2u w; w.x = cvt_pk_bf16(o[0], o[1]); w.y = cvt_pk_bf16(o[2], o[3]); ((v2u*)(H + (size_t)row * DM))[lane + 64 * j] = w; } }
-    }
 }
 
 template <int WIN> __device__ __forceinline__ v4u pool_diff(const bf16_t* zp, int tpos) {
@@ -575,23 +583,41 @@
 }
 
 
-constexpr int N_PHASES = 2 + 12 * DEPTH;
+constexpr int N_PHASES = 2 + 9 * DEPTH;
 __device__ __forceinline__ bool make_job(ArgsP a, int l, int s, int q, pg8::Job& J) {
-    unsigned char* ws = a->ws; float* X = a->out;
-    bf16_t* H = (bf16_t*)(ws + WS_H); bf16_t* MIX = (bf16_t*)(ws + WS_MIX); bf16_t* PP = (bf16_t*)(ws + WS_MIX);
-    J.a_pn_step = 0; J.nM = M / 256; J.O = nullptr; J.ldc = DM; J.c0 = nullptr; J.c1 = nullptr; J.c2 = nullptr; J.base = nullptr; J.out = nullptr; J.pp = nullptr;
-    if (s == 1 && q == 0) { J.A = H; J.Bt = (const bf16_t*)(ws + WS_WIN) + (size_t)l * NZ * DM; J.lda = DM; J.ldb = DM; J.K = DM; J.nN = NZ / 256; J.mode = 0; J.O = (bf16_t*)(ws + WS_Z); J.ldc = NZ; return true; }
-    if (s == 3 && q == 0) { J.A = (const bf16_t*)(ws + WS_ALORA); J.Bt = (const bf16_t*)(ws + WS_WLORA) + (size_t)l * 4096 * KL; J.lda = KL; J.ldb = KL; J.K = KL; J.nN = 16; J.mode = 3; J.O = (bf16_t*)(ws + WS_PLANES); J.ldc = RW;
+    unsigned char* ws = a->ws; u64* SS = (u64*)(ws + WS_SS);
+    bf16_t* XC = (bf16_t*)(ws + ((l & 1) ? WS_XQ : WS_H)); bf16_t* XN = (bf16_t*)(ws + ((l & 1) ? WS_H : WS_XQ));
+    bf16_t* MIX = (bf16_t*)(ws + WS_MIX); bf16_t* PP = (bf16_t*)(ws + WS_MIX);
+    J.a_pn_step = 0; J.nM = M / 256; J.O = nullptr; J.ldc = DM; J.c0 = nullptr; J.c1 = nullptr; J.c2 = nullptr; J.base = nullptr; J.out = nullptr; J.pp = nullptr; J.ss_in = nullptr; J.ss_out = nullptr;
+    if (s == 0 && q == 0) { J.A = XC; J.Bt = (const bf16_t*)(ws + WS_WIN) + (size_t)l * NZ * DM; J.lda = DM; J.ldb = DM; J.K = DM; J.nN = NZ / 256; J.mode = 0; J.O = (bf16_t*)(ws + WS_Z); J.ldc = NZ; J.ss_in = SS + (size_t)(3 * l) * M; return true; }
+    if (s == 2 && q == 0) { J.A = (const bf16_t*)(ws + WS_ALORA); J.Bt = (const bf16_t*)(ws + WS_WLORA) + (size_t)l * 4096 * KL; J.lda = KL; J.ldb = KL; J.K = KL; J.nN = 16; J.mode = 3; J.O = (bf16_t*)(ws + WS_PLANES); J.ldc = RW;
                             J.c0 = a->in[I_W0] + (size_t)l * RW; J.c1 = a->in[I_A0] + (size_t)l * RW; J.c2 = (l > 0) ? a->in[I_V0] + (size_t)(l - 1) * RW : nullptr; return true; }
-    if (s == 3 && q == 1) { J.A = (const bf16_t*)(ws + WS_DPOOL); J.Bt = (const bf16_t*)(ws + WS_WPOOL) + (size_t)l * 1024 * 256; J.lda = RW; J.ldb = 256; J.K = 256; J.a_pn_step = 256; J.nN = 4; J.mode = 2; J.O = MIX; J.ldc = DM;
+    if (s == 2 && q == 1) { J.A = (const bf16_t*)(ws + WS_DPOOL); J.Bt = (const bf16_t*)(ws + WS_WPOOL) + (size_t)l * 1024 * 256; J.lda = RW; J.ldb = 256; J.K = 256; J.a_pn_step = 256; J.nN = 4; J.mode = 2; J.O = MIX; J.ldc = DM;
                             J.c0 = a->in[I_POOL_SCALE] + (size_t)l * 1024; return true; }
-    if (s == 6 && q == 0) { J.A = MIX; J.Bt = (const bf16_t*)(ws + WS_WOUT) + (size_t)l * DM * DM; J.lda = DM; J.ldb = DM; J.K = DM; J.nN = DM / 256; J.mode = 4; J.base = (l == 0) ? a->in[I_X] : X; J.out = X; return true; }
-    if (s == 8 && q == 0) { J.A = H; J.Bt = (const bf16_t*)(ws + WS_WUP) + (size_t)l * DFF * DM; J.lda = DM; J.ldb = DM; J.K = DM; J.nN = DFF / 256; J.mode = 1; J.O = (bf16_t*)(ws + WS_U); J.ldc = DFF; return true; }
-    if (s == 8 && q == 1) { J.A = (const bf16_t*)(ws + WS_PB) + (size_t)l * M * DPLE; J.Bt = (const bf16_t*)(ws + WS_WPROJ) + (size_t)l * DM * DPLE; J.lda = DPLE; J.ldb = DPLE; J.K = DPLE; J.nN = DM / 256; J.mode = 0; J.O = PP; J.ldc = DM; return true; }
-    if (s == 9 && q == 0) { J.A = (const bf16_t*)(ws + WS_U); J.Bt = (const bf16_t*)(ws + WS_WDN) + (size_t)l * DM * DFF; J.lda = DFF; J.ldb = DFF; J.K = DFF; J.nN = DM / 256; J.mode = 4; J.base = X; J.out = X; return true; }
-    if (s == 11 && q == 0) { J.A = H; J.Bt = (const bf16_t*)(ws + WS_WGATE) + (size_t)l * DM * DM; J.lda = DM; J.ldb = DM; J.K = DM; J.nN = DM / 256; J.mode = 5; J.base = X; J.out = X; J.pp = PP; return true; }
+    if (s == 5 && q == 0) { J.A = MIX; J.Bt = (const bf16_t*)(ws + WS_WOUT) + (size_t)l * DM * DM; J.lda = DM; J.ldb = DM; J.K = DM; J.nN = DM / 256; J.mode = 4; J.base = XC; J.out = XC; J.ss_out = SS + (size_t)(3 * l + 1) * M; return true; }
+    if (s == 6 && q == 0) { J.A = XC; J.Bt = (const bf16_t*)(ws + WS_WUP) + (size_t)l * DFF * DM; J.lda = DM; J.ldb = DM; J.K = DM; J.nN = DFF / 256; J.mode = 1; J.O = (bf16_t*)(ws + WS_U); J.ldc = DFF; J.ss_in = SS + (size_t)(3 * l + 1) * M; return true; }
+    if (s == 6 && q == 1) { J.A = (const bf16_t*)(ws + WS_PB) + (size_t)l * M * DPLE; J.Bt = (const bf16_t*)(ws + WS_WPROJ) + (size_t)l * DM * DPLE; J.lda = DPLE; J.ldb = DPLE; J.K = DPLE; J.nN = DM / 256; J.mode = 0; J.O = PP; J.ldc = DM; return true; }
+    if (s == 7 && q == 0) { J.A = (const bf16_t*)(ws + WS_U); J.Bt = (const bf16_t*)(ws + WS_WDN) + (size_t)l * DM * DFF; J.lda = DFF; J.ldb = DFF; J.K = DFF; J.nN = DM / 256; J.mode = 4; J.base = XC; J.out = XC; J.ss_out = SS + (size_t)(3 * l + 2) * M; return true; }
+    if (s == 8 && q == 0) { J.A = XC; J.Bt = (const bf16_t*)(ws + WS_WGATE) + (size_t)l * DM * DM; J.lda = DM; J.ldb = DM; J.K = DM; J.nN = DM / 256; J.mode = 5; J.base = XC; J.out = XN; J.pp = PP; J.ss_in = SS + (size_t)(3 * l + 2) * M;
+                            J.ss_out = SS + (size_t)(3 * l + 3) * M; return true; }
     return false;
 }
+__device__ __forceinline__ void phase_final(ArgsP a, const int tid, const int bx) {
+    const int lane = tid & 63, wave = tid >> 6; const int gw = bx * 8 + wave, NW = gridDim.x * 8;
+    const bf16_t* X = (const bf16_t*)(a->ws + ((DEPTH & 1) ? WS_XQ : WS_H)); const u64* SS = (const u64*)(a->ws + WS_SS) + (size_t)(3 * DEPTH) * M; const float* g = a->in[I_FINAL_NORM]; float* out = a->out;
+    f32x8 gv[4];
+#pragma unroll
+    for (int j = 0; j < 4; ++j) gv[j] = ld8f(g + 8 * lane + 512 * j);
+    for (int row = gw; row < M; row += NW) {
+        const float rs = rsqrtf((float)SS[row] * SS_INV + NORM_EPS);
+#pragma unroll
+        for (int j = 0; j < 4; ++j) { const f32x8 o = up8(*(const v4u*)(X + (size_t)row * DM + 8 * lane + 512 * j)) * rs * gv[j]; float* op = out + (size_t)row * DM + 8 * lane + 512 * j;
+            *(f32x4*)op = (f32x4){o[0], o[1], o[2], o[3]}; *(f32x4*)(op + 4) = (f32x4){o[4], o[5], o[6], o[7]}; }
+    }
+}
+constexpr int dup_count() { int c = 0; for (int s = 0; s < 9; ++s) c += (PROBE_DUP >> s) & 1; return c; }
+constexpr int SUBS = 9 + dup_count(), PRE = 1 + ((PROBE_DUP >> 9) & 1);
+constexpr int N_PHASES_RUN = PRE + SUBS * DEPTH + 1;
 __global__ void __launch_bounds__(512, 2) fwd_megakernel(Args a_byval) {
     ArgsP a = (ArgsP)__builtin_amdgcn_kernarg_segment_ptr();
     extern __shared__ __attribute__((aligned(16))) unsigned char lds_raw[];
@@ -602,36 +628,24 @@
     __syncthreads();
     XcdBarrier xbar = xcd_barrier_post((unsigned*)a->ws, (volatile LAS unsigned*)(lds + BAR_LDS_OFF));
     const int ph_lo = a->ph_lo, ph_hi = a->ph_hi;
+    if (ph_lo < 0) grid.sync();
     for (int ph = ph_lo; ph < ph_hi; ++ph) {
-        if (ph > ph_lo) { if (ph == ph_lo + 1) grid.sync(); else xcd_barrier(xbar); }
+        if (ph > ph_lo) xcd_barrier(xbar);
         asm volatile("" : "+s"(a) :: "memory");
         int tid = threadIdx.x, bx = blockIdx.x; asm volatile("" : "+v"(tid), "+s"(bx));
-        float* X = a->out;
-        const bool fin = (ph == N_PHASES - 1);
-        const int l = (fin || ph == 0) ? 0 : (ph - 1) / 12, s = (ph == 0) ? 13 : fin ? 12 : (ph - 1) % 12;
-        int nrep = 1;
-        if (PROBE_REP & 1) { if (s == 4) nrep = 2; }
-        if (PROBE_REP & 2) { if (s == 1 || s == 3 || s == 8) nrep = 2; }
-        if (PROBE_REP & 4) { if (s == 0 || s == 7 || s == 10 || s == 2 || s == 5) nrep = 2; }
-        if (PROBE_REP & 8) { if (s == 13) nrep = 2; }
-        if (PROBE_REP & 16) { if (ph > ph_lo) xcd_barrier(xbar); }
-        for (int rep = 0; rep < nrep; ++rep) {
-        if (rep) __syncthreads();
-        asm volatile("" : "+v"(tid), "+s"(bx), "+s"(a) :: "memory");
+        int l = 0, s;
+        if (ph < PRE) s = 13;
+        else if (ph == N_PHASES_RUN - 1) s = 12;
+        else { l = (ph - PRE) / SUBS; const int qq = (ph - PRE) % SUBS; int c = 0; s = 0;
+               for (; s < 9; ++s) { const int n = 1 + ((PROBE_DUP >> s) & 1); if (qq < c + n) break; c += n; } }
         if (s == 13) { phase_convert(a, lds, tid, bx); }
-        else if (s == 0 || s == 7 || s == 10 || s == 12) {
-            const float* xs = (s == 0 && l == 0) ? a->in[I_X] : X;
-            const float* gp = (s == 0) ? a->in[I_ATTN_NORM] + (size_t)l * DM : (s == 7) ? a->in[I_MLP_NORM] + (size_t)l * DM : (s == 10) ? a->in[I_PLE_NORM] + (size_t)l * DM : a->in[I_FINAL_NORM];
-            phase_norm(xs, gp, (bf16_t*)(a->ws + WS_H), fin ? X : nullptr, tid, bx);
-        } else if (s == 2) { phase_prepa(a, l, tid, bx); }
-        else if (s == 4) { const int vcu = (G % 8 == 0) ? (bx % 8) * (G / 8) + bx / 8 : bx; for (int u = vcu; u < 256; u += G) scan_unit(a, l, u, lds, tid); }
-        else if (s == 5) { phase_post(a, l, tid, bx); }
+        else if (s == 12) { phase_final(a, tid, bx); }
+        else if (s == 1) { phase_prepa(a, l, tid, bx); }
+        else if (s == 3) { const int vcu = (G % 8 == 0) ? (bx % 8) * (G / 8) + bx / 8 : bx; for (int u = vcu; u < 256; u += G) scan_unit(a, l, u, lds, tid); }
+        else if (s == 4) { phase_post(a, l, tid, bx); }
         else {
             for (int q = 0; q < 2; ++q) { pg8::Job J; if (!make_job(a, l, s, q, J)) break;
                 pg8::StaticOrder S; S.init(J.nM, J.nN, G, bx); pg8::gemm_phase(lds, J, S, tid); }
-            if (PROBE_REP & 128) { if (s == 6 || s == 9 || s == 11) { pg8::Job J; make_job(a, l, s, 0, J); J.mode = 0; J.O = (bf16_t*)(a->ws + (size_t)919 * MiB); J.ldc = DM; __syncthreads();
-                pg8::StaticOrder S; S.init(J.nM, J.nN, G, bx); pg8::gemm_phase(lds, J, S, tid); } }
-        }
         }
     }
 }
@@ -656,12 +670,12 @@
     a.out = (float*)d_out; a.ws = (unsigned char*)d_ws;
     if (hipMemsetAsync(d_ws, 0, 65536, stream) != hipSuccess) { fprintf(stderr, "kernel_launch: memset of barrier words failed\n"); return; }
 #if MK_PER_PHASE_LAUNCH
-    for (int ph = 0; ph < N_PHASES; ++ph) {
+    for (int ph = 0; ph < N_PHASES_RUN; ++ph) {
         a.ph_lo = ph; a.ph_hi = ph + 1;
         hipLaunchKernelGGL(fwd_megakernel, dim3(grid), dim3(512), LDS_BYTES, stream, a);
     }
 #else
-    a.ph_lo = 0; a.ph_hi = N_PHASES;
+    a.ph_lo = 0; a.ph_hi = N_PHASES_RUN;
     void* args[] = {&a};
     hipError_t e = hipLaunchCooperativeKernel((const void*)fwd_megakernel, dim3(grid), dim3(512), args, LDS_BYTES, stream);
     if (e != hipSuccess) fprintf(stderr, "cooperative launch failed: %s (grid %d)\n", hipGetErrorString(e), grid);
```
